# Kernel tuning notes

Hardware: AMD Instinct MI355X
Metric: run time of the kernel (lower is better)

Reference implementation:

```python
"""Two layers of a hybrid decoder trunk with parallel head groups (Hymba-style).

Each layer applies a sandwich-normalised token-mixing sub-layer and then a sandwich-normalised
squared-ReLU MLP sub-layer. The token mixer splits its width between two head groups that read
the same RMS-normalised input through ONE combined input projection:
  * RWKV-7 time mixing (16 heads x 64): data-dependent decay, in-context learning rate,
    vector-valued delta-rule state update, value residual to layer 0, output gate.
  * MoBA block-sparse causal attention (8 heads x 128, rotary theta 1e4): 256-key blocks, each
    query keeps the top-3 fully-past blocks by q . mean(k_block) plus its own block (causal).
The two group outputs are concatenated and mapped by ONE output projection.

Inputs:  x (BATCH, SEQ, D_MODEL) float32 plus per-layer weights stacked on a leading DEPTH axis
         (value-residual weights on a leading DEPTH-1 axis, used by layers 1..DEPTH-1).
Output:  (BATCH, SEQ, D_MODEL).
"""
import jax, jax.numpy as jnp
from jax import lax

D_MODEL = 2048
BATCH = 2
SEQ = 4096
DEPTH = 2

MIX_WIDTH = D_MODEL
RWKV_WIDTH = MIX_WIDTH // 2
RWKV_HEAD = 64
RWKV_HEADS = RWKV_WIDTH // RWKV_HEAD
DECAY_LORA = 64
ICLR_LORA = 64
VRES_LORA = 32
GATE_LORA = 128
ATTN_WIDTH = MIX_WIDTH - RWKV_WIDTH
ATTN_HEAD = 128
ATTN_HEADS = ATTN_WIDTH // ATTN_HEAD
MOBA_BLOCK = 256
MOBA_TOPK = 3
QUERY_CHUNK = 16
ROPE_THETA = 10000.0
D_FF = 4 * D_MODEL
NORM_EPS = 1e-6
LNX_EPS = 64e-5
N_SHIFT = 3 * RWKV_WIDTH + DECAY_LORA + ICLR_LORA + GATE_LORA
N_IN = N_SHIFT + 3 * ATTN_WIDTH


def rms_norm(x, gain):
    xf = x.astype(jnp.float32)
    y = xf * lax.rsqrt(jnp.mean(xf * xf, axis=-1, keepdims=True) + NORM_EPS)
    return (y * gain.astype(jnp.float32)).astype(x.dtype)


def token_shift(z, mu):
    prev = jnp.pad(z[:, :-1], ((0, 0), (1, 0), (0, 0)))
    return z + (prev - z) * mu


def wkv7_scan(r, w, k, v, a, b):
    bsz, _, nh, n = r.shape

    def step(state, inp):
        r_t, w_t, k_t, v_t, a_t, b_t = inp
        sa = jnp.einsum('bhij,bhj->bhi', state, a_t)
        state = (state * w_t[:, :, None, :] + sa[..., None] * b_t[:, :, None, :]
                 + v_t[..., None] * k_t[:, :, None, :])
        return state, jnp.einsum('bhij,bhj->bhi', state, r_t)

    xs = tuple(jnp.moveaxis(t, 1, 0) for t in (r, w, k, v, a, b))
    state0 = jnp.zeros((bsz, nh, n, n), jnp.float32)
    _, y = lax.scan(step, state0, xs)
    return jnp.moveaxis(y, 0, 1)


def rwkv7_mix(zs, v_first, vres, w0, w2, a0, a2, g2, k_k, k_a, r_k, lnx_g, lnx_b):
    bsz, s, _ = zs.shape
    c = RWKV_WIDTH
    f32 = jnp.float32
    r, k, v = zs[..., :c], zs[..., c:2 * c], zs[..., 2 * c:3 * c]
    o = 3 * c
    wd = zs[..., o:o + DECAY_LORA]
    o += DECAY_LORA
    ad = zs[..., o:o + ICLR_LORA]
    o += ICLR_LORA
    gd = zs[..., o:o + GATE_LORA]
    w_log = -jax.nn.softplus(-(w0 + jnp.tanh(wd) @ w2)) - 0.5
    decay = jnp.exp(-jnp.exp(w_log.astype(f32)))
    a = jax.nn.sigmoid(a0 + ad @ a2)
    g = jax.nn.sigmoid(gd) @ g2
    if vres is not None:
        vd, v0, v2 = vres
        v = v + (v_first - v) * jax.nn.sigmoid(v0 + vd @ v2)
    heads = lambda t: t.reshape(bsz, s, RWKV_HEADS, RWKV_HEAD).astype(f32)
    kk = heads(k * k_k)
    kk = kk / jnp.maximum(jnp.sqrt(jnp.sum(kk * kk, axis=-1, keepdims=True)), 1e-12)
    k = k * (1 + (a - 1) * k_a)
    rh, kh, vh, ah = heads(r), heads(k), heads(v), heads(a)
    y = wkv7_scan(rh, heads(decay), kh, vh, -kk, kk * ah)
    mu = jnp.mean(y, axis=-1, keepdims=True)
    var = jnp.mean(jnp.square(y - mu), axis=-1, keepdims=True)
    yn = ((y - mu) * lax.rsqrt(var + LNX_EPS)).reshape(bsz, s, c)
    yn = yn * lnx_g.astype(f32) + lnx_b.astype(f32)
    bonus = jnp.sum(rh * kh * r_k.astype(f32), axis=-1, keepdims=True) * vh
    out = (yn + bonus.reshape(bsz, s, c)) * g.astype(f32)
    return out.astype(zs.dtype), v


def rope(x, positions):
    half = x.shape[-1] // 2
    inv_freq = ROPE_THETA ** (-jnp.arange(half, dtype=jnp.float32) / half)
    ang = positions.astype(jnp.float32)[:, None] * inv_freq[None, :]
    cos, sin = jnp.cos(ang), jnp.sin(ang)
    xf = x.astype(jnp.float32)
    x1, x2 = xf[..., :half], xf[..., half:]
    return jnp.concatenate([x1 * cos - x2 * sin, x2 * cos + x1 * sin], axis=-1).astype(x.dtype)


def moba_attention(q, k, v):
    bsz, nh, s, dh = q.shape
    f32 = jnp.float32
    nb = -(-s // MOBA_BLOCK)
    s_pad = nb * MOBA_BLOCK
    pad = ((0, 0), (0, 0), (0, s_pad - s), (0, 0))
    q, k, v = (jnp.pad(t, pad) for t in (q, k, v))
    k_blk = k.reshape(bsz, nh, nb, MOBA_BLOCK, dh).astype(f32)
    v_blk = v.reshape(bsz, nh, nb, MOBA_BLOCK, dh).astype(f32)
    k_mean = jnp.mean(k_blk, axis=3)
    gate = jnp.einsum('bhsd,bhnd->bhsn', q.astype(f32), k_mean)
    q_blk = jnp.arange(s_pad) // MOBA_BLOCK
    past = jnp.arange(nb)[None, :] < q_blk[:, None]
    gate = jnp.where(past, gate, -jnp.inf)
    topk = min(MOBA_TOPK, nb)
    sel_score, sel_idx = lax.top_k(gate, topk)
    sel_valid = jnp.isfinite(sel_score)

    n_chunks = s_pad // QUERY_CHUNK
    scale = dh ** -0.5

    def to_chunks(t):
        t = t.reshape(bsz, nh, n_chunks, QUERY_CHUNK, *t.shape[3:])
        return jnp.moveaxis(t, 2, 0)

    b_idx = jnp.arange(bsz)[:, None, None, None]
    h_idx = jnp.arange(nh)[None, :, None, None]
    q_offs = jnp.arange(QUERY_CHUNK)
    k_offs = jnp.arange(MOBA_BLOCK)

    def attend(inp):
        c, q_c, idx_c, valid_c = inp
        start = c * QUERY_CHUNK
        own = start // MOBA_BLOCK
        k_sel = k_blk[b_idx, h_idx, idx_c]
        v_sel = v_blk[b_idx, h_idx, idx_c]
        k_own = lax.dynamic_index_in_dim(k_blk, own, axis=2, keepdims=False)
        v_own = lax.dynamic_index_in_dim(v_blk, own, axis=2, keepdims=False)
        qf = q_c.astype(f32) * scale
        s_sel = jnp.einsum('bhqd,bhqkjd->bhqkj', qf, k_sel)
        s_sel = jnp.where(valid_c[..., None], s_sel, -jnp.inf)
        s_sel = s_sel.reshape(bsz, nh, QUERY_CHUNK, topk * MOBA_BLOCK)
        s_own = jnp.einsum('bhqd,bhjd->bhqj', qf, k_own)
        q_pos = start + q_offs
        k_pos = own * MOBA_BLOCK + k_offs
        s_own = jnp.where(k_pos[None, :] <= q_pos[:, None], s_own, -jnp.inf)
        p = jax.nn.softmax(jnp.concatenate([s_sel, s_own], axis=-1), axis=-1)
        p_sel = p[..., :topk * MOBA_BLOCK].reshape(bsz, nh, QUERY_CHUNK, topk, MOBA_BLOCK)
        p_own = p[..., topk * MOBA_BLOCK:]
        o = (jnp.einsum('bhqkj,bhqkjd->bhqd', p_sel, v_sel)
             + jnp.einsum('bhqj,bhjd->bhqd', p_own, v_own))
        return o.astype(q_c.dtype)

    out = lax.map(attend, (jnp.arange(n_chunks), to_chunks(q), to_chunks(sel_idx), to_chunks(sel_valid)))
    out = jnp.moveaxis(out, 0, 2).reshape(bsz, nh, s_pad, dh)
    return out[:, :, :s]


def setup_inputs(seed: int = 0) -> dict:
    key = jax.random.key(seed)
    ks = iter(jax.random.split(key, 32))
    nrm = lambda shape, scale: jax.random.normal(next(ks), shape, jnp.float32) * scale
    gain = lambda shape: 1.0 + nrm(shape, 0.05)
    unif = lambda shape: jax.random.uniform(next(ks), shape, jnp.float32)
    L, Lv, C = DEPTH, DEPTH - 1, RWKV_WIDTH
    return {
        'x': nrm((BATCH, SEQ, D_MODEL), 1.0),
        'norm_mix_pre': gain((L, D_MODEL)),
        'norm_mix_post': gain((L, D_MODEL)),
        'norm_mlp_pre': gain((L, D_MODEL)),
        'norm_mlp_post': gain((L, D_MODEL)),
        'w_in': nrm((L, D_MODEL, N_IN), D_MODEL ** -0.5),
        'w_in_vres': nrm((Lv, D_MODEL, VRES_LORA), D_MODEL ** -0.5),
        'shift_mu': unif((L, N_SHIFT)),
        'shift_mu_vres': unif((Lv, VRES_LORA)),
        'decay_w0': nrm((L, C), 0.5),
        'decay_w2': nrm((L, DECAY_LORA, C), 0.5 * DECAY_LORA ** -0.5),
        'iclr_a0': nrm((L, C), 0.5),
        'iclr_a2': nrm((L, ICLR_LORA, C), 0.5 * ICLR_LORA ** -0.5),
        'vres_v0': nrm((Lv, C), 0.5),
        'vres_v2': nrm((Lv, VRES_LORA, C), 0.5 * VRES_LORA ** -0.5),
        'gate_g2': nrm((L, GATE_LORA, C), GATE_LORA ** -0.5),
        'k_k': 0.85 + nrm((L, C), 0.05),
        'k_a': gain((L, C)),
        'r_k': nrm((L, RWKV_HEADS, RWKV_HEAD), 0.1),
        'lnx_gain': gain((L, C)),
        'lnx_bias': nrm((L, C), 0.01),
        'w_out': nrm((L, MIX_WIDTH, D_MODEL), MIX_WIDTH ** -0.5),
        'w_up': nrm((L, D_MODEL, D_FF), D_MODEL ** -0.5),
        'w_down': nrm((L, D_FF, D_MODEL), D_FF ** -0.5),
    }


def reference(x, norm_mix_pre, norm_mix_post, norm_mlp_pre, norm_mlp_post, w_in, w_in_vres,
              shift_mu, shift_mu_vres, decay_w0, decay_w2, iclr_a0, iclr_a2, vres_v0, vres_v2,
              gate_g2, k_k, k_a, r_k, lnx_gain, lnx_bias, w_out, w_up, w_down):
    bsz, s, _ = x.shape
    positions = jnp.arange(s)
    v_first = None
    for i in range(DEPTH):
        h = rms_norm(x, norm_mix_pre[i])
        w_comb = w_in[i] if i == 0 else jnp.concatenate([w_in[i], w_in_vres[i - 1]], axis=1)
        z = h @ w_comb
        z_rwkv = token_shift(z[..., :N_SHIFT], shift_mu[i])
        z_att = z[..., N_SHIFT:N_IN]
        vres = None if i == 0 else (token_shift(z[..., N_IN:], shift_mu_vres[i - 1]),
                                    vres_v0[i - 1], vres_v2[i - 1])
        y_r, v_r = rwkv7_mix(z_rwkv, v_first, vres, decay_w0[i], decay_w2[i], iclr_a0[i], iclr_a2[i],
                             gate_g2[i], k_k[i], k_a[i], r_k[i], lnx_gain[i], lnx_bias[i])
        if i == 0:
            v_first = v_r
        qkv = z_att.reshape(bsz, s, 3, ATTN_HEADS, ATTN_HEAD)
        q = rope(jnp.transpose(qkv[:, :, 0], (0, 2, 1, 3)), positions)
        k = rope(jnp.transpose(qkv[:, :, 1], (0, 2, 1, 3)), positions)
        v = jnp.transpose(qkv[:, :, 2], (0, 2, 1, 3))
        y_a = jnp.transpose(moba_attention(q, k, v), (0, 2, 1, 3)).reshape(bsz, s, ATTN_WIDTH)
        y = jnp.concatenate([y_r, y_a], axis=-1) @ w_out[i]
        x = x + rms_norm(y, norm_mix_post[i])
        h = rms_norm(x, norm_mlp_pre[i])
        m = jnp.square(jax.nn.relu(h @ w_up[i])) @ w_down[i]
        x = x + rms_norm(m, norm_mlp_post[i])
    return x
```

## Files before the change

### kernel.hip

```cpp
#include <hip/hip_runtime.h>
#include <cstdio>
#include <cstdint>
namespace pg8 {
#define PG8_LAS __attribute__((address_space(3)))
typedef unsigned short bf16_t;
typedef short bf16x8 __attribute__((ext_vector_type(8)));
typedef float f32x4 __attribute__((ext_vector_type(4)));
typedef unsigned u32x4 __attribute__((ext_vector_type(4)));
constexpr int BM = 256, BK = 64, HALF = 128, HTB = HALF * BK * 2  , STAGE_BYTES = 8 * HTB, NXCD = 8, WGM = 8;

__host__ __device__ __forceinline__ int lds_byte(int r, int c) { const int st = (r >> 4) * 2 + (c >> 5), rr = r & 15, cc = c & 31, ob = rr * 64 + cc * 2; return st * 1024 + (ob ^ (((ob >> 9) & 1) << 5)); }
__host__ __device__ __forceinline__ void stage_rc(int b, int& R, int& C) { const int st = b / 1024, sb = b % 1024, swz = sb ^ (((sb >> 9) & 1) << 5); R = (st >> 1) * 16 + swz / 64; C = (st & 1) * 32 + (swz % 64) / 2; }
__host__ __device__ __forceinline__ int perm32(int rho) { const int n = rho >> 4, i = rho & 15; return 8 * (i >> 2) + 4 * n + (i & 3); }

struct Unit { int pm, pn; };
struct Gemm { const bf16_t* A; const bf16_t* Bt; int M, N, K; };

struct StaticOrder {
    int nM, nN, nwg, G, c;
    __host__ __device__ void init(int M, int N, int G_, int c_) { nM = M / BM; nN = N / BM; nwg = nM * nN; G = G_; c = c_; }
    __host__ __device__ bool next(int i, Unit& u) const {
        const long L = (long)i * G + c; if (L >= nwg) return false;
        int wgid = (int)L; { const int q = nwg / NXCD, r = nwg % NXCD, xcd = wgid % NXCD, off = wgid / NXCD; wgid = (xcd < r ? xcd * (q + 1) : r * (q + 1) + (xcd - r) * q) + off; }
        const int nig = WGM * nN, gid = wgid / nig, fm = gid * WGM, gsz = (nM - fm) < WGM ? (nM - fm) : WGM;
        u.pm = fm + ((wgid % nig) % gsz); u.pn = (wgid % nig) / gsz; return true;
    }
    __device__ __forceinline__ void a_ready(const Unit&) const {}
    __device__ __forceinline__ void done(const Unit&) const {}
};

__device__ __forceinline__ unsigned cvt_pk_bf16(float lo, float hi) { unsigned r; asm volatile("v_cvt_pk_bf16_f32 %0, %1, %2" : "=v"(r) : "v"(lo), "v"(hi)); return r; }
struct EpiF32 {
    static constexpr bool PERM = false, AFTER_DRAIN = false;
    float* C; int ldc;
    __device__ __forceinline__ void operator()(const f32x4 (&acc)[2][2][4][2], const Unit& u, int wr, int wc, int fr, int fq) const {
        const int row0 = u.pm * BM + wr * 64 + fr, col0 = u.pn * BM + wc * 32 + 4 * fq;
#pragma unroll
        for (int ai = 0; ai < 2; ++ai)
#pragma unroll
            for (int m = 0; m < 4; ++m) { float* rowp = C + (size_t)(row0 + ai * HALF + m * 16) * ldc + col0;
#pragma unroll
                for (int bj = 0; bj < 2; ++bj)
#pragma unroll
                    for (int n = 0; n < 2; ++n) *(f32x4*)(rowp + bj * HALF + n * 16) = acc[ai][bj][m][n]; }
    }
};
template <int ACT  > struct EpiBf16 {
    static constexpr bool PERM = true, AFTER_DRAIN = false;
    bf16_t* O; int ldc;
    __device__ __forceinline__ void operator()(const f32x4 (&acc)[2][2][4][2], const Unit& u, int wr, int wc, int fr, int fq) const {
        const int row0 = u.pm * BM + wr * 64 + fr; const int col0 = u.pn * BM + wc * 32 + 8 * fq;
#pragma unroll
        for (int ai = 0; ai < 2; ++ai)
#pragma unroll
            for (int m = 0; m < 4; ++m) { bf16_t* rowp = O + (size_t)(row0 + ai * HALF + m * 16) * ldc + col0;
#pragma unroll
                for (int bj = 0; bj < 2; ++bj) { f32x4 v0 = acc[ai][bj][m][0], v1 = acc[ai][bj][m][1];
                    if (ACT == 2) {
#pragma unroll
                        for (int e = 0; e < 4; ++e) { float a = v0[e] > 0.f ? v0[e] : 0.f; v0[e] = a * a; float b = v1[e] > 0.f ? v1[e] : 0.f; v1[e] = b * b; } }
                    u32x4 w; w.x = cvt_pk_bf16(v0[0], v0[1]); w.y = cvt_pk_bf16(v0[2], v0[3]); w.z = cvt_pk_bf16(v1[0], v1[1]); w.w = cvt_pk_bf16(v1[2], v1[3]);
                    *(u32x4*)(rowp + bj * HALF) = w; } }
    }
};

template <class Epi, class Sched, bool ALIGN_EPI = false, bool SP2 = false>
__device__ __forceinline__ void gemm_phase(PG8_LAS unsigned char* lds, const Gemm g, const Sched& S, const Epi& E, const int tid) {
    const int wid = __builtin_amdgcn_readfirstlane(tid >> 6), lane = tid & 63, wr = wid >> 2, wc = wid & 3, fr = lane & 15, fq = lane >> 4;
    const int K = g.K, nt = K / BK;
    unsigned voffA[2], voffB[2];
#pragma unroll
    for (int i = 0; i < 2; ++i) { int R, C; stage_rc(tid * 16 + i * 8192, R, C); const int Rb = Epi::PERM ? ((R & ~31) + perm32(R & 31)) : R;
        voffA[i] = (unsigned)(R * K + C) * 2u; voffB[i] = (unsigned)(Rb * K + C) * 2u; }
    const size_t kstep = (size_t)(BK * 2);
    const size_t hstep = (size_t)HALF * K * 2;
    const size_t tstep = 2 * hstep;
    const unsigned ldsw = (unsigned)wid * 1024u;
    const int aoff = lds_byte(wr * 64 + fr, fq * 8), boff = lds_byte(wc * 32 + fr, fq * 8);
#define PG8_SA(b, h) (((b) * 2 + (h)) * HTB)
#define PG8_SB(b, h) ((4 + (b) * 2 + (h)) * HTB)
#define PG8_STAGE(bufoff, gbase, voff) do { _Pragma("unroll") for (int _i = 0; _i < 2; ++_i) \
        __builtin_amdgcn_global_load_lds((const unsigned*)((const char*)(gbase) + (voff)[_i]), (PG8_LAS unsigned*)(lds + (bufoff) + ldsw + _i * 8192), 16, 0, 0); } while (0)
#define PG8_LDA(dst, b, h) do { _Pragma("unroll") for (int m = 0; m < 4; ++m) _Pragma("unroll") for (int k = 0; k < 2; ++k) dst[m][k] = *(const PG8_LAS bf16x8*)(lds + PG8_SA(b, h) + aoff + m * 2048 + k * 1024); } while (0)
#define PG8_LDB(dst, b, h) do { _Pragma("unroll") for (int n = 0; n < 2; ++n) _Pragma("unroll") for (int k = 0; k < 2; ++k) dst[n][k] = *(const PG8_LAS bf16x8*)(lds + PG8_SB(b, h) + boff + n * 2048 + k * 1024); } while (0)
#define PG8_MMA(ai, bj, At, Bt) do { __builtin_amdgcn_s_setprio(1); _Pragma("unroll") for (int m = 0; m < 4; ++m) _Pragma("unroll") for (int n = 0; n < 2; ++n) _Pragma("unroll") for (int k = 0; k < 2; ++k) \
        acc[ai][bj][m][n] = __builtin_amdgcn_mfma_f32_16x16x32_bf16(Bt[n][k], At[m][k], acc[ai][bj][m][n], 0, 0, 0); __builtin_amdgcn_s_setprio(0); } while (0)
#define PG8_WAIT_V(n) asm volatile("s_waitcnt vmcnt(" #n ")" ::: "memory")
#define PG8_WAIT_L(n) asm volatile("s_waitcnt lgkmcnt(" #n ")" ::: "memory")
#define PG8_BAR __builtin_amdgcn_s_barrier()
#define PG8_SCHED __builtin_amdgcn_sched_barrier(0)
    Unit cur, nxt; int ui = 0;
    if (!S.next(0, cur)) return;
    f32x4 acc[2][2][4][2];
#pragma unroll
    for (int a = 0; a < 2; ++a)
#pragma unroll
        for (int b = 0; b < 2; ++b)
#pragma unroll
            for (int m = 0; m < 4; ++m)
#pragma unroll
                for (int n = 0; n < 2; ++n) acc[a][b][m][n] = (f32x4){0.f, 0.f, 0.f, 0.f};
    bf16x8 At[4][2], B0[2][2], B1[2][2];
    const char* cA = (const char*)g.A + (size_t)cur.pm * tstep; const char* cB = (const char*)g.Bt + (size_t)cur.pn * tstep;
    S.a_ready(cur);
    if constexpr (SP2) {
        PG8_STAGE(PG8_SB(0, 0), cB, voffB); PG8_STAGE(PG8_SB(0, 1), cB + hstep, voffB); PG8_STAGE(PG8_SA(0, 0), cA, voffA); PG8_STAGE(PG8_SA(0, 1), cA + hstep, voffA);
        if (wr == 1) PG8_BAR;
        PG8_WAIT_V(2); PG8_BAR;
        PG8_STAGE(PG8_SB(1, 0), cB + kstep, voffB); PG8_STAGE(PG8_SA(1, 0), cA + kstep, voffA); PG8_STAGE(PG8_SB(1, 1), cB + hstep + kstep, voffB);
        PG8_WAIT_V(6); PG8_BAR;
    } else {
        PG8_STAGE(PG8_SB(0, 0), cB, voffB); PG8_STAGE(PG8_SA(0, 0), cA, voffA); PG8_STAGE(PG8_SB(0, 1), cB + hstep, voffB); PG8_STAGE(PG8_SA(0, 1), cA + hstep, voffA);
        if (wr == 1) PG8_BAR;
        PG8_WAIT_V(4); PG8_BAR;
        PG8_STAGE(PG8_SB(1, 0), cB + kstep, voffB); PG8_STAGE(PG8_SA(1, 0), cA + kstep, voffA); PG8_STAGE(PG8_SB(1, 1), cB + hstep + kstep, voffB);
        PG8_WAIT_V(6); PG8_BAR;
    }
    for (;;) {
        const bool has_next = S.next(ui + 1, nxt);
        const char* nA = has_next ? (const char*)g.A + (size_t)nxt.pm * tstep : cA; const char* nB = has_next ? (const char*)g.Bt + (size_t)nxt.pn * tstep : cB;
        for (int t = 0; t < nt; t += 2) {
            const bool last = (t == nt - 2);
            const char* a1 = cA + (size_t)(t + 1) * kstep;
            const char* a2 = last ? nA : cA + (size_t)(t + 2) * kstep; const char* b2 = last ? nB : cB + (size_t)(t + 2) * kstep;
            const char* a3 = a2 + kstep; const char* b3 = b2 + kstep;
            if (last && has_next) S.a_ready(nxt);
            if constexpr (SP2) {
            PG8_LDB(B0, 0, 0); PG8_LDB(B1, 0, 1); PG8_SCHED; PG8_LDA(At, 0, 0); PG8_STAGE(PG8_SA(1, 1), a1 + hstep, voffA);
            PG8_WAIT_V(8); PG8_WAIT_L(0); PG8_BAR; PG8_MMA(0, 0, At, B0); PG8_MMA(0, 1, At, B1); PG8_BAR; PG8_SCHED;
            PG8_LDA(At, 0, 1); PG8_STAGE(PG8_SB(0, 0), b2, voffB); PG8_STAGE(PG8_SB(0, 1), b2 + hstep, voffB); PG8_STAGE(PG8_SA(0, 0), a2, voffA);
            PG8_WAIT_V(8); PG8_WAIT_L(0); PG8_BAR; PG8_MMA(1, 0, At, B0); PG8_MMA(1, 1, At, B1); PG8_BAR; PG8_SCHED;
            PG8_LDB(B0, 1, 0); PG8_LDB(B1, 1, 1); PG8_SCHED; PG8_LDA(At, 1, 0); PG8_STAGE(PG8_SA(0, 1), a2 + hstep, voffA);
            PG8_WAIT_V(8); PG8_WAIT_L(0); PG8_BAR; PG8_MMA(0, 0, At, B0); PG8_MMA(0, 1, At, B1); PG8_BAR; PG8_SCHED;
            PG8_LDA(At, 1, 1); PG8_STAGE(PG8_SB(1, 0), b3, voffB); PG8_STAGE(PG8_SB(1, 1), b3 + hstep, voffB); PG8_STAGE(PG8_SA(1, 0), a3, voffA);
            PG8_WAIT_V(8); PG8_WAIT_L(0); PG8_BAR; PG8_MMA(1, 0, At, B0); PG8_MMA(1, 1, At, B1); PG8_BAR; PG8_SCHED;
            } else {
            PG8_LDB(B0, 0, 0); PG8_SCHED; PG8_LDA(At, 0, 0); PG8_STAGE(PG8_SA(1, 1), a1 + hstep, voffA);
            PG8_WAIT_L(8); PG8_BAR; PG8_WAIT_L(0); PG8_MMA(0, 0, At, B0); PG8_BAR; PG8_SCHED;
            PG8_LDB(B1, 0, 1); PG8_STAGE(PG8_SB(0, 0), b2, voffB);
            PG8_BAR; PG8_WAIT_L(0); PG8_MMA(0, 1, At, B1); PG8_BAR;
            PG8_LDA(At, 0, 1); PG8_STAGE(PG8_SA(0, 0), a2, voffA);
            PG8_BAR; PG8_WAIT_L(0); PG8_MMA(1, 0, At, B0); PG8_BAR; PG8_SCHED;
            PG8_STAGE(PG8_SB(0, 1), b2 + hstep, voffB);
            PG8_WAIT_V(6); PG8_BAR; PG8_MMA(1, 1, At, B1); PG8_BAR;
            PG8_LDB(B0, 1, 0); PG8_SCHED; PG8_LDA(At, 1, 0); PG8_STAGE(PG8_SA(0, 1), a2 + hstep, voffA);
            PG8_WAIT_L(8); PG8_BAR; PG8_WAIT_L(0); PG8_MMA(0, 0, At, B0); PG8_BAR; PG8_SCHED;
            PG8_LDB(B1, 1, 1); PG8_STAGE(PG8_SB(1, 0), b3, voffB);
            PG8_BAR; PG8_WAIT_L(0); PG8_MMA(0, 1, At, B1); PG8_BAR;
            PG8_LDA(At, 1, 1); PG8_STAGE(PG8_SA(1, 0), a3, voffA);
            PG8_BAR; PG8_WAIT_L(0); PG8_MMA(1, 0, At, B0); PG8_BAR; PG8_SCHED;
            PG8_STAGE(PG8_SB(1, 1), b3 + hstep, voffB);
            PG8_WAIT_V(6); PG8_BAR; PG8_MMA(1, 1, At, B1); PG8_BAR;
            }
        }
        if constexpr (ALIGN_EPI) { if (wr == 0) PG8_BAR; }
        if constexpr (!Epi::AFTER_DRAIN) { E(acc, cur, wr, wc, fr, fq); S.done(cur); }
        if (!has_next) break;
#pragma unroll
        for (int a = 0; a < 2; ++a)
#pragma unroll
            for (int b = 0; b < 2; ++b)
#pragma unroll
                for (int m = 0; m < 4; ++m)
#pragma unroll
                    for (int n = 0; n < 2; ++n) acc[a][b][m][n] = (f32x4){0.f, 0.f, 0.f, 0.f};
        cur = nxt; cA = nA; cB = nB; ++ui;
        if constexpr (ALIGN_EPI) { if (wr == 1) PG8_BAR; }
    }
    PG8_WAIT_V(0);
    if constexpr (!ALIGN_EPI) { if (wr == 0) PG8_BAR; }
    PG8_BAR;
    if constexpr (Epi::AFTER_DRAIN) { E.fused(acc, cur, wr, wc, fr, fq, lds, wid, lane); S.done(cur); }
#undef PG8_SA
#undef PG8_SB
#undef PG8_STAGE
#undef PG8_LDA
#undef PG8_LDB
#undef PG8_MMA
#undef PG8_WAIT_V
#undef PG8_WAIT_L
#undef PG8_BAR
#undef PG8_SCHED
}
}

#define GAS __attribute__((address_space(1)))
#define LAS __attribute__((address_space(3)))
typedef unsigned short bf16;
typedef unsigned v4u __attribute__((ext_vector_type(4)));
typedef unsigned v2u __attribute__((ext_vector_type(2)));
typedef float f32x4 __attribute__((ext_vector_type(4)));
typedef float f32x16 __attribute__((ext_vector_type(16)));
typedef short bf16x8 __attribute__((ext_vector_type(8)));
typedef GAS unsigned gu32;
#define RLX_AGENT __ATOMIC_RELAXED, __HIP_MEMORY_SCOPE_AGENT
#define LDS_WAIT() asm volatile("s_waitcnt lgkmcnt(0)" ::: "memory")
#define VM_WAIT() asm volatile("s_waitcnt vmcnt(0)" ::: "memory")

constexpr int NWAVES = 8, NTHR = 512;
constexpr int BATCH = 2, SEQ = 4096, T = BATCH * SEQ, D = 2048, C = 1024, NH = 16, HD = 64;
constexpr int AH = 8, AD = 128, MB = 256, NBLK = SEQ / MB;
constexpr int NSHIFT = 3328, NIN = 6400, NZ = 6656, FF = 8192;
constexpr int ZQ = 3328, ZK = 4352, ZV = 5376, ZVD = 6400;
constexpr int DEPTH = 2;
constexpr float NORM_EPS = 1e-6f, LNX_EPS = 64e-5f;

constexpr size_t MiB = 1u << 20;
constexpr size_t WS_CTL = 0, CTL_ZERO_BYTES = 1 * MiB;
constexpr size_t WS_WIN = 1 * MiB, WS_WOUT = 27 * MiB, WS_WUP = 35 * MiB, WS_WDN = 67 * MiB;
constexpr size_t WS_VF = 99 * MiB;
constexpr size_t WS_HN = 131 * MiB;
constexpr size_t WS_YC = 163 * MiB;
constexpr size_t WS_Z = 195 * MiB;
constexpr size_t WS_XL = 299 * MiB;
constexpr size_t WS_LW = 304 * MiB;
constexpr size_t WS_ROPE = 323 * MiB;
constexpr size_t WS_SV = 325 * MiB;
constexpr size_t WS_SG = 341 * MiB;
constexpr size_t WS_AQ = 357 * MiB, WS_AK = 373 * MiB, WS_AVT = 389 * MiB;
constexpr size_t WS_KM = 405 * MiB;
constexpr size_t WS_CHUNK = 406 * MiB;
constexpr size_t WS_U = 195 * MiB;
constexpr size_t WS_Y2 = 195 * MiB;
constexpr size_t WS_M = 131 * MiB;
constexpr size_t WS_END = 502 * MiB;
constexpr int CW_BAR = 4096;

constexpr int RING_BYTES = 147456;
constexpr int LDSCTL_OFF = RING_BYTES, MISC_OFF = LDSCTL_OFF + 320;
constexpr int LDS_BYTES = RING_BYTES + 1024;
constexpr int PTAB_OFF = MISC_OFF + 128;

__device__ __forceinline__ unsigned f2bf(float f) { unsigned u = __builtin_bit_cast(unsigned, f); return (u + 0x7fffu + ((u >> 16) & 1u)) >> 16; }
__device__ __forceinline__ unsigned pk2(float lo, float hi) { return f2bf(lo) | (f2bf(hi) << 16); }
__device__ __forceinline__ float bf2f(unsigned short b) { return __builtin_bit_cast(float, (unsigned)b << 16); }
__device__ __forceinline__ float bflo(unsigned w) { return __builtin_bit_cast(float, w << 16); }
__device__ __forceinline__ float bfhi(unsigned w) { return __builtin_bit_cast(float, w & 0xffff0000u); }

#define XB_TMO      128
#define XB_XCNT(j)  (256  + 64 * (j))
#define XB_XSUB(j)  (1280 + 64 * (j))
#define XB_XGEN(j)  (2304 + 64 * (j))
#define XB_TOP      3328
#define XB_TOPGEN   3392
#define XCD_BAR_WORDS 3456
#define XB_SPIN_CAP (1u << 20)
__device__ __forceinline__ unsigned xb_ld(unsigned* p)              { return __hip_atomic_load(p, __ATOMIC_RELAXED, __HIP_MEMORY_SCOPE_AGENT); }
__device__ __forceinline__ unsigned xb_add(unsigned* p, unsigned v) { return __hip_atomic_fetch_add(p, v, __ATOMIC_RELAXED, __HIP_MEMORY_SCOPE_AGENT); }
__device__ __forceinline__ unsigned xb_xcc_id() { return (unsigned)__builtin_amdgcn_s_getreg((3 << 11) | 20) & 0xFu; }
#define XB_SPIN(cond, bar) do { unsigned _sp = 0; while (cond) { __builtin_amdgcn_s_sleep(1); \
    if ((++_sp & 255u) == 0u) { if (xb_ld(&(bar)[XB_TMO])) break; if (_sp > XB_SPIN_CAP) { atomicAdd(&(bar)[XB_TMO], 1u); break; } } } } while (0)
struct XcdBarrier { unsigned* bar; unsigned x; volatile LAS unsigned* st; };
__device__ __forceinline__ XcdBarrier xcd_barrier_post(unsigned* bar, volatile LAS unsigned* st) {
    XcdBarrier b; b.bar = bar; b.x = xb_xcc_id(); b.st = st;
    if (threadIdx.x == 0) (void)xb_add(&bar[XB_XCNT(b.x)], 1u);
    return b;
}
__device__ __forceinline__ void xcd_barrier_complete(unsigned* bar, unsigned x, unsigned& nloc, unsigned& nx) {
    const unsigned G = gridDim.x * gridDim.y * gridDim.z;
    unsigned sum, cnt, mine, sp = 0u;
    for (;;) {
        sum = 0u; cnt = 0u; mine = 0u;
#pragma unroll
        for (unsigned j = 0; j < 16; ++j) { const unsigned c = xb_ld(&bar[XB_XCNT(j)]); sum += c; cnt += (c > 0u) ? 1u : 0u; mine = (j == x) ? c : mine; }
        if (sum == G) break;
        __builtin_amdgcn_s_sleep(1);
        if ((++sp & 255u) == 0u) { if (xb_ld(&bar[XB_TMO])) break; if (sp > XB_SPIN_CAP) { atomicAdd(&bar[XB_TMO], 1u); break; } }
    }
    nloc = mine > 0u ? mine : 1u; nx = cnt > 0u ? cnt : 1u;
}
__device__ __forceinline__ void xcd_barrier(const XcdBarrier& b) {
    asm volatile("s_waitcnt vmcnt(0)" ::: "memory");
    __syncthreads();
    if (threadIdx.x == 0) {
        unsigned* bar = b.bar;
        __builtin_amdgcn_s_waitcnt(0);
        unsigned nloc = b.st[0], nx = b.st[1];
        if (nloc == 0u) { xcd_barrier_complete(bar, b.x, nloc, nx); b.st[0] = nloc; b.st[1] = nx; }
        const unsigned old = xb_add(&bar[XB_XSUB(b.x)], 1u);
        const unsigned gen = old / nloc;
        if (old + 1u == (gen + 1u) * nloc) {
            __builtin_amdgcn_fence(__ATOMIC_RELEASE, "agent");
            asm volatile("s_waitcnt vmcnt(0)" ::: "memory");
            const unsigned og = xb_add(&bar[XB_TOP], 1u);
            const unsigned tg = og / nx;
            if (og + 1u == (tg + 1u) * nx) xb_add(&bar[XB_TOPGEN], 1u);
            else XB_SPIN(xb_ld(&bar[XB_TOPGEN]) == tg, bar);
            __builtin_amdgcn_fence(__ATOMIC_ACQUIRE, "agent");
            xb_add(&bar[XB_XGEN(b.x)], 1u);
            asm volatile("s_waitcnt vmcnt(0)" ::: "memory");
        } else {
            XB_SPIN(xb_ld(&bar[XB_XGEN(b.x)]) == gen, bar);
            __builtin_amdgcn_fence(__ATOMIC_ACQUIRE, "agent");
            asm volatile("s_waitcnt vmcnt(0)" ::: "memory");
        }
    }
    __syncthreads();
}

struct Frame {
    LAS unsigned char* lds;
    volatile LAS unsigned* MISC;
    gu32* ctl;
    int tid, lane, wave, vcu, G, bx;
    float* out;
    unsigned char* ws;
};
enum { I_X = 0, I_NMIXPRE, I_NMIXPOST, I_NMLPPRE, I_NMLPPOST, I_WIN, I_WINV, I_MU, I_MUV, I_W0, I_W2, I_A0, I_A2, I_V0, I_V2, I_G2, I_KK, I_KA, I_RK, I_LNG, I_LNB, I_WOUT, I_WUP, I_WDN };

__device__ __forceinline__ const float* inp_(const Frame& F, int i) {
    const unsigned long long v = *(const LAS unsigned long long*)(F.lds + PTAB_OFF + 8 * i);
    const unsigned lo = __builtin_amdgcn_readfirstlane((unsigned)v), hi = __builtin_amdgcn_readfirstlane((unsigned)(v >> 32));
    return (const float*)(((unsigned long long)hi << 32) | lo);
}
#define INP(i) inp_(F, (i))
#define DPP_ADD(v, ctrl) ((v) + __builtin_bit_cast(float, __builtin_amdgcn_update_dpp(0, __builtin_bit_cast(int, (v)), (ctrl), 0xF, 0xF, true)))
__device__ __forceinline__ float wave_sum(float v) {
    v = DPP_ADD(v, 0xB1);
    v = DPP_ADD(v, 0x4E);
    v = DPP_ADD(v, 0x141);
    v = DPP_ADD(v, 0x140);
    v += __shfl_xor(v, 16); v += __shfl_xor(v, 32);
    return v;
}
__device__ __forceinline__ void transpose_item(const float* W, int K, int N, bf16* WT, int row_off, LAS float* scr, int item, int lane) {
    const int nblk = N / 32, kb = item / nblk, nb = item % nblk, k0 = 64 * kb, n0 = 32 * nb;
#pragma unroll 8
    for (int i = 0; i < 32; ++i) { const int kk = 2 * i + (lane >> 5); scr[kk * 33 + (lane & 31)] = W[(size_t)(k0 + kk) * N + n0 + (lane & 31)]; }
    LDS_WAIT(); asm volatile("" ::: "memory");
    const int c = lane & 7;
#pragma unroll
    for (int j = 0; j < 4; ++j) { const int n = (lane >> 3) + 8 * j; const LAS float* s = scr + (8 * c) * 33 + n;
        v4u o; o.x = pk2(s[0 * 33], s[1 * 33]); o.y = pk2(s[2 * 33], s[3 * 33]); o.z = pk2(s[4 * 33], s[5 * 33]); o.w = pk2(s[6 * 33], s[7 * 33]);
        *(GAS v4u*)(WT + (size_t)(row_off + n0 + n) * K + k0 + 8 * c) = o; }
    LDS_WAIT(); asm volatile("" ::: "memory");
}
__device__ __forceinline__ void rmsnorm_row_to_bf16(const float* xrow, const float* gain, bf16* orow, int lane) {
    const GAS f32x4* xr = (const GAS f32x4*)xrow + lane; const GAS f32x4* gr = (const GAS f32x4*)gain + lane;
    f32x4 v[8]; float s = 0.f;
#pragma unroll
    for (int j = 0; j < 8; ++j) { v[j] = xr[64 * j]; s += (v[j].x * v[j].x + v[j].y * v[j].y) + (v[j].z * v[j].z + v[j].w * v[j].w); }
    const float rs = 1.0f / sqrtf(wave_sum(s) * (1.f / D) + NORM_EPS);
    GAS v2u* o8 = (GAS v2u*)orow + lane;
#pragma unroll
    for (int j = 0; j < 8; ++j) { const f32x4 g = gr[64 * j]; v2u w; w.x = pk2(v[j].x * rs * g.x, v[j].y * rs * g.y); w.y = pk2(v[j].z * rs * g.z, v[j].w * rs * g.w); o8[64 * j] = w; }
}
__device__ __forceinline__ void ph_convert(Frame& F, int L) {
    LAS float* scr = (LAS float*)(F.lds + F.wave * 16384);
    const int gw = F.vcu * NWAVES + F.wave, NGW = F.G * NWAVES;
    bf16* WinT = (bf16*)(F.ws + WS_WIN); bf16* WoutT = (bf16*)(F.ws + WS_WOUT); bf16* WupT = (bf16*)(F.ws + WS_WUP); bf16* WdnT = (bf16*)(F.ws + WS_WDN);
    constexpr int I_IN = (D / 64) * (NIN / 32), I_VR = (D / 64), I_OUT = (D / 64) * (D / 32), I_UP = (D / 64) * (FF / 32), I_DN = (FF / 64) * (D / 32);
    const int nvr = (L > 0) ? I_VR : 0;
    const int NITEMS = I_IN + nvr + I_OUT + I_UP + I_DN;
    for (int it = gw; it < NITEMS; it += NGW) {
        int r = it;
        if (r < I_IN) { transpose_item(INP(I_WIN) + (size_t)L * D * NIN, D, NIN, WinT, 0, scr, r, F.lane); continue; } r -= I_IN;
        if (r < nvr) { transpose_item(INP(I_WINV) + (size_t)(L - 1) * D * 32, D, 32, WinT, NIN, scr, r, F.lane); continue; } r -= nvr;
        if (r < I_OUT) { transpose_item(INP(I_WOUT) + (size_t)L * D * D, D, D, WoutT, 0, scr, r, F.lane); continue; } r -= I_OUT;
        if (r < I_UP) { transpose_item(INP(I_WUP) + (size_t)L * D * FF, D, FF, WupT, 0, scr, r, F.lane); continue; } r -= I_UP;
        transpose_item(INP(I_WDN) + (size_t)L * FF * D, FF, D, WdnT, 0, scr, r, F.lane);
    }
    if (L > 0) {
        const int gt = F.vcu * NTHR + F.tid, NGT = F.G * NTHR;
        for (int i = gt; i < (NZ - NIN - 32) * (D / 8); i += NGT) *(GAS v4u*)(WinT + (size_t)(NIN + 32) * D + (size_t)i * 8) = (v4u){0u, 0u, 0u, 0u};
    }
    {
        bf16* W2T = (bf16*)(F.ws + WS_LW); bf16* A2T = W2T + C * 64; bf16* G2T = A2T + C * 64; bf16* V2T = G2T + C * 128;
        for (int it = gw; it < 32 + 32 + 64; it += NGW) {
            if (it < 32) transpose_item(INP(I_W2) + (size_t)L * 64 * C, 64, C, W2T, 0, scr, it, F.lane);
            else if (it < 64) transpose_item(INP(I_A2) + (size_t)L * 64 * C, 64, C, A2T, 0, scr, it - 32, F.lane);
            else transpose_item(INP(I_G2) + (size_t)L * 128 * C, 128, C, G2T, 0, scr, it - 64, F.lane);
        }
        const int gt = F.vcu * NTHR + F.tid, NGT = F.G * NTHR;
        if (L > 0) { const float* v2 = INP(I_V2) + (size_t)(L - 1) * 32 * C; for (int i = gt; i < 32 * C; i += NGT) { const int cch = i >> 5, k = i & 31; V2T[i] = (bf16)f2bf(v2[(size_t)k * C + cch]); } }
        if (L == 0) { float* RC = (float*)(F.ws + WS_ROPE); float* RS = RC + SEQ * 64;
            for (int i = gt; i < SEQ * 64; i += NGT) { const int pos = i >> 6, d = i & 63; const float inv_freq = exp2f(-(float)d * (13.287712379549449f / 64.0f)); float sn, cs; sincosf((float)pos * inv_freq, &sn, &cs); RC[i] = cs; RS[i] = sn; } }
    }
    if (L == 0) {
        bf16* HN = (bf16*)(F.ws + WS_HN);
        for (int m = gw; m < T; m += NGW) rmsnorm_row_to_bf16(INP(I_X) + (size_t)m * D, INP(I_NMIXPRE), HN + (size_t)m * D, F.lane);
    }
}
__device__ __forceinline__ void ph_resnorm(Frame& F, const float* y, const float* xin, const float* gA, const float* gB, float* xout, bf16* hn) {
    const int gw = F.vcu * NWAVES + F.wave, NGW = F.G * NWAVES;
    for (int m = gw; m < T; m += NGW) {
        const GAS f32x4* yr = (const GAS f32x4*)(y + (size_t)m * D) + F.lane; const GAS f32x4* xr = (const GAS f32x4*)(xin + (size_t)m * D) + F.lane;
        const GAS f32x4* ga = (const GAS f32x4*)gA + F.lane;
        f32x4 v[8]; float s = 0.f;
#pragma unroll
        for (int j = 0; j < 8; ++j) { v[j] = yr[64 * j]; s += (v[j].x * v[j].x + v[j].y * v[j].y) + (v[j].z * v[j].z + v[j].w * v[j].w); }
        const float rs = 1.0f / sqrtf(wave_sum(s) * (1.f / D) + NORM_EPS);
        float s2 = 0.f;
        GAS f32x4* xo = (GAS f32x4*)(xout + (size_t)m * D) + F.lane;
#pragma unroll
        for (int j = 0; j < 8; ++j) { const f32x4 g = ga[64 * j]; const f32x4 x = xr[64 * j];
            v[j].x = x.x + v[j].x * rs * g.x; v[j].y = x.y + v[j].y * rs * g.y; v[j].z = x.z + v[j].z * rs * g.z; v[j].w = x.w + v[j].w * rs * g.w;
            xo[64 * j] = v[j]; s2 += (v[j].x * v[j].x + v[j].y * v[j].y) + (v[j].z * v[j].z + v[j].w * v[j].w); }
        if (gB) {
            const float rs2 = 1.0f / sqrtf(wave_sum(s2) * (1.f / D) + NORM_EPS);
            const GAS f32x4* gb = (const GAS f32x4*)gB + F.lane; GAS v2u* o8 = (GAS v2u*)(hn + (size_t)m * D) + F.lane;
#pragma unroll
            for (int j = 0; j < 8; ++j) { const f32x4 g = gb[64 * j]; v2u w; w.x = pk2(v[j].x * rs2 * g.x, v[j].y * rs2 * g.y); w.y = pk2(v[j].z * rs2 * g.z, v[j].w * rs2 * g.w); o8[64 * j] = w; }
        }
    }
}
__device__ __forceinline__ float sigmoidf_(float x) { return 1.0f / (1.0f + __expf(-x)); }
__device__ __forceinline__ float softplusf_(float x) { return fmaxf(x, 0.f) + log1pf(__expf(-fabsf(x))); }

__device__ __forceinline__ void prep_xl_items(Frame& F, int L) {
    const bf16* Z = (const bf16*)(F.ws + WS_Z); bf16* XL = (bf16*)(F.ws + WS_XL);
    const float* mu = INP(I_MU) + (size_t)L * NSHIFT; const float* muv = INP(I_MUV) + (size_t)(L > 0 ? L - 1 : 0) * 32;
    const int gt = F.vcu * NTHR + F.tid, NGT = F.G * NTHR;
    for (int it = gt; it < T * 36; it += NGT) {
        const int t = it / 36, j8 = it - t * 36, s = t & (SEQ - 1);
        v4u o = (v4u){0u, 0u, 0u, 0u};
        if (j8 < 32 || L > 0) {
            const int col = (j8 < 32) ? (3072 + 8 * j8) : (ZVD + 8 * (j8 - 32));
            const float* mup = (j8 < 32) ? (mu + col) : (muv + 8 * (j8 - 32));
            const v4u zc = *(const GAS v4u*)(Z + (size_t)t * NZ + col);
            v4u zp = (v4u){0u, 0u, 0u, 0u}; if (s) zp = *(const GAS v4u*)(Z + (size_t)(t - 1) * NZ + col);
            const f32x4 m0 = *(const GAS f32x4*)mup, m1 = *(const GAS f32x4*)(mup + 4);
            float f[8];
#pragma unroll
            for (int q = 0; q < 4; ++q) { const float c0 = bflo(zc[q]), c1 = bfhi(zc[q]), p0 = bflo(zp[q]), p1 = bfhi(zp[q]);
                const float ma = (q < 2) ? m0[2 * q] : m1[2 * q - 4], mb = (q < 2) ? m0[2 * q + 1] : m1[2 * q - 3];
                f[2 * q] = c0 + (p0 - c0) * ma; f[2 * q + 1] = c1 + (p1 - c1) * mb; }
            if (j8 < 8) {
#pragma unroll
                for (int q = 0; q < 8; ++q) f[q] = tanhf(f[q]);
            } else if (j8 >= 16 && j8 < 32) {
#pragma unroll
                for (int q = 0; q < 8; ++q) f[q] = sigmoidf_(f[q]);
            }
            o = (v4u){pk2(f[0], f[1]), pk2(f[2], f[3]), pk2(f[4], f[5]), pk2(f[6], f[7])};
        }
        *(GAS v4u*)(XL + (size_t)t * 288 + 8 * j8) = o;
    }
}
constexpr float QSC = 0.08838834764831845f * 1.4426950408889634f;
__device__ __forceinline__ void prep_attn_unit(Frame& F, int u) {
    const bf16* Z = (const bf16*)(F.ws + WS_Z);
    bf16* AQ = (bf16*)(F.ws + WS_AQ); bf16* AKp = (bf16*)(F.ws + WS_AK); float* KM = (float*)(F.ws + WS_KM);
    const float* RC = (const float*)(F.ws + WS_ROPE); const float* RS = RC + SEQ * 64;
    const int b = u / (NBLK * AH), rem = u % (NBLK * AH), blk = rem / AH, h = rem % AH;
    const int tid = F.tid, d = 8 * (tid & 7), tg = tid >> 3;
    const int tb = b * SEQ + blk * MB;
    LAS float* red = (LAS float*)F.lds;
    __syncthreads();
    float ks[16];
#pragma unroll
    for (int q = 0; q < 16; ++q) ks[q] = 0.f;
#pragma unroll
    for (int i = 0; i < 4; ++i) {
        const int tok = tg + 64 * i; const int pos = blk * MB + tok; const size_t t = (size_t)(tb + tok);
        const f32x4 c0 = *(const GAS f32x4*)(RC + pos * 64 + d), c1 = *(const GAS f32x4*)(RC + pos * 64 + d + 4);
        const f32x4 s0 = *(const GAS f32x4*)(RS + pos * 64 + d), s1 = *(const GAS f32x4*)(RS + pos * 64 + d + 4);
        const v4u ql = *(const GAS v4u*)(Z + t * NZ + ZQ + h * AD + d), qh = *(const GAS v4u*)(Z + t * NZ + ZQ + h * AD + 64 + d);
        const v4u kl = *(const GAS v4u*)(Z + t * NZ + ZK + h * AD + d), kh = *(const GAS v4u*)(Z + t * NZ + ZK + h * AD + 64 + d);
        float qlo[8], qhi[8], klo[8], khi[8];
#pragma unroll
        for (int q = 0; q < 4; ++q) { qlo[2 * q] = bflo(ql[q]); qlo[2 * q + 1] = bfhi(ql[q]); qhi[2 * q] = bflo(qh[q]); qhi[2 * q + 1] = bfhi(qh[q]);
            klo[2 * q] = bflo(kl[q]); klo[2 * q + 1] = bfhi(kl[q]); khi[2 * q] = bflo(kh[q]); khi[2 * q + 1] = bfhi(kh[q]); }
        float oq1[8], oq2[8], ok1[8], ok2[8];
#pragma unroll
        for (int q = 0; q < 8; ++q) { const float cs = (q < 4) ? c0[q] : c1[q - 4], sn = (q < 4) ? s0[q] : s1[q - 4];
            oq1[q] = (qlo[q] * cs - qhi[q] * sn) * QSC; oq2[q] = (qhi[q] * cs + qlo[q] * sn) * QSC; ok1[q] = klo[q] * cs - khi[q] * sn; ok2[q] = khi[q] * cs + klo[q] * sn;
            ks[q] += ok1[q]; ks[8 + q] += ok2[q]; }
        *(GAS v4u*)(AQ + t * C + h * AD + d) = (v4u){pk2(oq1[0], oq1[1]), pk2(oq1[2], oq1[3]), pk2(oq1[4], oq1[5]), pk2(oq1[6], oq1[7])};
        *(GAS v4u*)(AQ + t * C + h * AD + 64 + d) = (v4u){pk2(oq2[0], oq2[1]), pk2(oq2[2], oq2[3]), pk2(oq2[4], oq2[5]), pk2(oq2[6], oq2[7])};
        *(GAS v4u*)(AKp + t * C + h * AD + d) = (v4u){pk2(ok1[0], ok1[1]), pk2(ok1[2], ok1[3]), pk2(ok1[4], ok1[5]), pk2(ok1[6], ok1[7])};
        *(GAS v4u*)(AKp + t * C + h * AD + 64 + d) = (v4u){pk2(ok2[0], ok2[1]), pk2(ok2[2], ok2[3]), pk2(ok2[4], ok2[5]), pk2(ok2[6], ok2[7])};
    }
    *(LAS f32x4*)(red + tg * 128 + d) = (f32x4){ks[0], ks[1], ks[2], ks[3]}; *(LAS f32x4*)(red + tg * 128 + d + 4) = (f32x4){ks[4], ks[5], ks[6], ks[7]};
    *(LAS f32x4*)(red + tg * 128 + 64 + d) = (f32x4){ks[8], ks[9], ks[10], ks[11]}; *(LAS f32x4*)(red + tg * 128 + 64 + d + 4) = (f32x4){ks[12], ks[13], ks[14], ks[15]};
    __syncthreads();
    if (tid < 128) { float s = 0.f;
#pragma unroll 8
        for (int w = 0; w < 64; ++w) s += red[w * 128 + tid];
        KM[((size_t)(b * AH + h) * NBLK + blk) * AD + tid] = s * (1.0f / MB); }
}
__device__ __forceinline__ void ph_prep(Frame& F, int L) {
    prep_xl_items(F, L);
    for (int u = F.vcu; u < BATCH * NBLK * AH; u += F.G) prep_attn_unit(F, u);
}

typedef short bf16x4 __attribute__((ext_vector_type(4)));
constexpr int NCHK = SEQ / 64;
constexpr int NUNIT = BATCH * NH * NCHK;
constexpr int CP = 144, MATB = 64 * CP;
constexpr int L_ARA = 0, L_ARR = MATB, L_BKB = 2 * MATB, L_BKK = 3 * MATB, L_AT = 4 * MATB, L_BT = 5 * MATB, L_KT = 6 * MATB, L_VT = 7 * MATB;
constexpr int L_AAB = 8 * MATB, L_AAK = 9 * MATB, L_ARB = 10 * MATB, L_ARK = 11 * MATB, L_ND = 12 * MATB, L_TB = L_ND + 4096;
constexpr int XLP = 592;
constexpr int L_XL = 8 * MATB, L_LW = L_XL + 64 * XLP, L_LA = L_LW + 16384, L_LV = L_LA + 8192, L_SEG = L_LV + 8192, L_GL = L_SEG + 2048;
static_assert(L_TB + 2048 <= L_SEG && L_GL + 256 <= RING_BYTES, "wkv LDS map");
constexpr int L_W2T = L_ARA, L_PT = L_BKB, L_QT = L_BKK;
constexpr size_t WS_CM = WS_CHUNK, WS_CG = WS_CM + (size_t)NUNIT * 8192, WS_CRY = WS_CG + (size_t)NUNIT * 16384, WS_CYC = WS_CRY + (size_t)NUNIT * 8192;
static_assert(WS_CYC + (size_t)NUNIT * 16384 <= WS_END, "chunk outputs");
constexpr size_t WS_CS = WS_HN;
constexpr size_t WS_BON = WS_HN + (size_t)NUNIT * 8192;
static_assert(WS_BON + (size_t)T * NH * 4 <= WS_YC, "HN region");

__device__ __forceinline__ f32x4 mfma32(bf16x8 a, bf16x8 b, f32x4 c) { return __builtin_amdgcn_mfma_f32_16x16x32_bf16(a, b, c, 0, 0, 0); }
__device__ __forceinline__ f32x4 mfma16(bf16x4 a, bf16x4 b, f32x4 c) { return __builtin_amdgcn_mfma_f32_16x16x16bf16_1k(a, b, c, 0, 0, 0); }
__device__ __forceinline__ v2u pk4(f32x4 v) { v2u w; w.x = pk2(v[0], v[1]); w.y = pk2(v[2], v[3]); return w; }

__device__ __forceinline__ void wkv_r1_unit(Frame& F, int L, int unit) {
    const int c = unit % NCHK, bh = unit / NCHK, h = bh % NH, b = bh / NH;
    const int tid = F.tid, lane = F.lane, w = F.wave, fr = lane & 15, g = lane >> 4;
    LAS unsigned char* lds = F.lds;
    const bf16* Z = (const bf16*)(F.ws + WS_Z);
    const size_t tok0 = (size_t)b * SEQ + (size_t)c * 64;
    __syncthreads();
    { const bf16* XLg = (const bf16*)(F.ws + WS_XL) + tok0 * 288;
      for (int idx = tid; idx < 64 * 36; idx += NTHR) { const int row = idx / 36, ch = idx - row * 36;
          *(LAS v4u*)(lds + L_XL + row * XLP + ch * 16) = *(const GAS v4u*)(XLg + row * 288 + ch * 8); } }
    __syncthreads();
    {
        const int nt = w & 3, mt0 = 2 * (w >> 2), cl = 16 * nt + fr, ch = h * HD + cl;
        const bf16* W2T = (const bf16*)(F.ws + WS_LW); const bf16* A2T = W2T + C * 64; const bf16* G2T = A2T + C * 64; const bf16* V2T = G2T + C * 128;
        bf16* SG = (bf16*)(F.ws + WS_SG);
        const float w0c = INP(I_W0)[(size_t)L * C + ch], a0c = INP(I_A0)[(size_t)L * C + ch];
        const LAS unsigned char* xa0 = lds + L_XL + (16 * mt0 + fr) * XLP + g * 16; const LAS unsigned char* xa1 = xa0 + 16 * XLP;
        {
            const bf16x8 b0 = *(const GAS bf16x8*)(W2T + (size_t)ch * 64 + 8 * g), b1 = *(const GAS bf16x8*)(W2T + (size_t)ch * 64 + 32 + 8 * g);
            f32x4 c0 = (f32x4){0.f, 0.f, 0.f, 0.f}, c1 = c0;
            c0 = mfma32(*(const LAS bf16x8*)(xa0), b0, c0); c0 = mfma32(*(const LAS bf16x8*)(xa0 + 64), b1, c0);
            c1 = mfma32(*(const LAS bf16x8*)(xa1), b0, c1); c1 = mfma32(*(const LAS bf16x8*)(xa1 + 64), b1, c1);
#pragma unroll
            for (int i = 0; i < 4; ++i) { const float wl0 = -softplusf_(-(c0[i] + w0c)) - 0.5f, wl1 = -softplusf_(-(c1[i] + w0c)) - 0.5f;
                ((LAS float*)(lds + L_LW))[(16 * mt0 + 4 * g + i) * 64 + cl] = -__expf(wl0); ((LAS float*)(lds + L_LW))[(16 * mt0 + 16 + 4 * g + i) * 64 + cl] = -__expf(wl1); }
        }
        {
            const bf16x8 b0 = *(const GAS bf16x8*)(A2T + (size_t)ch * 64 + 8 * g), b1 = *(const GAS bf16x8*)(A2T + (size_t)ch * 64 + 32 + 8 * g);
            f32x4 c0 = (f32x4){0.f, 0.f, 0.f, 0.f}, c1 = c0;
            c0 = mfma32(*(const LAS bf16x8*)(xa0 + 128), b0, c0); c0 = mfma32(*(const LAS bf16x8*)(xa0 + 192), b1, c0);
            c1 = mfma32(*(const LAS bf16x8*)(xa1 + 128), b0, c1); c1 = mfma32(*(const LAS bf16x8*)(xa1 + 192), b1, c1);
#pragma unroll
            for (int i = 0; i < 4; ++i) { ((LAS unsigned short*)(lds + L_LA))[(16 * mt0 + 4 * g + i) * 64 + cl] = (unsigned short)f2bf(sigmoidf_(c0[i] + a0c));
                ((LAS unsigned short*)(lds + L_LA))[(16 * mt0 + 16 + 4 * g + i) * 64 + cl] = (unsigned short)f2bf(sigmoidf_(c1[i] + a0c)); }
        }
        {
            f32x4 c0 = (f32x4){0.f, 0.f, 0.f, 0.f}, c1 = c0;
#pragma unroll
            for (int ks = 0; ks < 4; ++ks) { const bf16x8 bb = *(const GAS bf16x8*)(G2T + (size_t)ch * 128 + 32 * ks + 8 * g);
                c0 = mfma32(*(const LAS bf16x8*)(xa0 + 256 + 64 * ks), bb, c0); c1 = mfma32(*(const LAS bf16x8*)(xa1 + 256 + 64 * ks), bb, c1); }
#pragma unroll
            for (int i = 0; i < 4; ++i) { SG[(tok0 + 16 * mt0 + 4 * g + i) * C + ch] = (bf16)f2bf(c0[i]); SG[(tok0 + 16 * mt0 + 16 + 4 * g + i) * C + ch] = (bf16)f2bf(c1[i]); }
        }
        if (L > 0) {
            const float v0c = INP(I_V0)[(size_t)(L - 1) * C + ch];
            const bf16x8 b0 = *(const GAS bf16x8*)(V2T + (size_t)ch * 32 + 8 * g);
            f32x4 c0 = (f32x4){0.f, 0.f, 0.f, 0.f}, c1 = c0;
            c0 = mfma32(*(const LAS bf16x8*)(xa0 + 512), b0, c0); c1 = mfma32(*(const LAS bf16x8*)(xa1 + 512), b0, c1);
#pragma unroll
            for (int i = 0; i < 4; ++i) { ((LAS unsigned short*)(lds + L_LV))[(16 * mt0 + 4 * g + i) * 64 + cl] = (unsigned short)f2bf(sigmoidf_(c0[i] + v0c));
                ((LAS unsigned short*)(lds + L_LV))[(16 * mt0 + 16 + 4 * g + i) * 64 + cl] = (unsigned short)f2bf(sigmoidf_(c1[i] + v0c)); }
        }
    }
    __syncthreads();
    {
        const int sg = w, j = lane, ch = h * HD + j;
        const float* mu = INP(I_MU) + (size_t)L * NSHIFT;
        const float mur = mu[ch], muk = mu[C + ch], muv = mu[2 * C + ch];
        const float kkc = INP(I_KK)[(size_t)L * C + ch], kac = INP(I_KA)[(size_t)L * C + ch], rkj = INP(I_RK)[(size_t)L * C + ch];
        float* VF = (float*)(F.ws + WS_VF); bf16* SVg = (bf16*)(F.ws + WS_SV);
        const size_t tokA = tok0 + 8 * sg;
        float zpr = 0.f, zpk = 0.f, zpv = 0.f;
        if (c != 0 || sg != 0) { const bf16* zp = Z + (tokA - 1) * NZ; zpr = bf2f(zp[ch]); zpk = bf2f(zp[C + ch]); zpv = bf2f(zp[2 * C + ch]); }
        float lw[8], cum[8], rf[8], kf[8], kkf[8], af[8]; unsigned vb[8];
#pragma unroll
        for (int e = 0; e < 8; ++e) {
            const bf16* zc = Z + (tokA + e) * NZ; const int t = 8 * sg + e;
            const float zr = bf2f(zc[ch]), zk = bf2f(zc[C + ch]), zv = bf2f(zc[2 * C + ch]);
            const float r = zr + (zpr - zr) * mur, k = zk + (zpk - zk) * muk; float v = zv + (zpv - zv) * muv;
            zpr = zr; zpk = zk; zpv = zv;
            lw[e] = ((const LAS float*)(lds + L_LW))[t * 64 + j];
            const float a = bf2f(((const LAS unsigned short*)(lds + L_LA))[t * 64 + j]);
            const size_t o = (tokA + e) * C + ch;
            if (L == 0) VF[o] = v; else { const float sv = bf2f(((const LAS unsigned short*)(lds + L_LV))[t * 64 + j]); v = v + (VF[o] - v) * sv; }
            vb[e] = f2bf(v); SVg[o] = (bf16)vb[e];
            float kk = k * kkc; const float ss = wave_sum(kk * kk); kk = kk / fmaxf(sqrtf(ss), 1e-12f);
            rf[e] = r; kf[e] = k * (1.f + (a - 1.f) * kac); kkf[e] = kk; af[e] = a;
        }
        float run = 0.f;
#pragma unroll
        for (int e = 0; e < 8; ++e) { run += lw[e]; cum[e] = run; }
        LAS float* seg = (LAS float*)(lds + L_SEG);
        seg[sg * 64 + j] = run;
        __syncthreads();
        float off = 0.f, tot = 0.f;
#pragma unroll
        for (int s2 = 0; s2 < 8; ++s2) { const float v = seg[s2 * 64 + j]; tot += v; off += (s2 < sg) ? v : 0.f; }
        if (sg == 0) ((LAS float*)(lds + L_GL))[j] = __expf(tot);
        unsigned at8[4], bt8[4], kt8[4], vt8[4];
        float* BON = (float*)(F.ws + WS_BON);
#pragma unroll
        for (int e = 0; e < 8; ++e) {
            const float cu = cum[e] + off, ce = cu - lw[e];
            const float eC = __expf(cu), eE = __expf(ce), eN = __expf(-cu);
            const unsigned At = f2bf(-kkf[e] * eE), Rt = f2bf(rf[e] * eC), Bt = f2bf(kkf[e] * af[e] * eN), Kt = f2bf(kf[e] * eN);
            const int t = 8 * sg + e;
            *(LAS unsigned short*)(lds + L_ARA + t * CP + j * 2) = (unsigned short)At;
            *(LAS unsigned short*)(lds + L_ARR + t * CP + j * 2) = (unsigned short)Rt;
            *(LAS unsigned short*)(lds + L_BKB + t * CP + j * 2) = (unsigned short)Bt;
            *(LAS unsigned short*)(lds + L_BKK + t * CP + j * 2) = (unsigned short)Kt;
            if (e & 1) { at8[e >> 1] |= At << 16; bt8[e >> 1] |= Bt << 16; kt8[e >> 1] |= Kt << 16; vt8[e >> 1] |= vb[e] << 16; }
            else { at8[e >> 1] = At; bt8[e >> 1] = Bt; kt8[e >> 1] = Kt; vt8[e >> 1] = vb[e]; }
            const float bs = wave_sum(rf[e] * kf[e] * rkj);
            if (j == 0) BON[(tok0 + t) * NH + h] = bs;
        }
        *(LAS v4u*)(lds + L_AT + j * CP + sg * 16) = (v4u){at8[0], at8[1], at8[2], at8[3]};
        *(LAS v4u*)(lds + L_BT + j * CP + sg * 16) = (v4u){bt8[0], bt8[1], bt8[2], bt8[3]};
        *(LAS v4u*)(lds + L_KT + j * CP + sg * 16) = (v4u){kt8[0], kt8[1], kt8[2], kt8[3]};
        *(LAS v4u*)(lds + L_VT + j * CP + sg * 16) = (v4u){vt8[0], vt8[1], vt8[2], vt8[3]};
    }
    __syncthreads();
    {
        const int tq = w & 3; const bool isA = w < 4;
        const LAS unsigned char* Bsrc = lds + (isA ? L_ARA : L_ARR) + (16 * tq + fr) * CP + g * 16;
        const bf16x8 b0 = *(const LAS bf16x8*)Bsrc, b1 = *(const LAS bf16x8*)(Bsrc + 64);
        const int t = 16 * tq + fr;
#pragma unroll
        for (int mt = 0; mt < 8; ++mt) {
            const int sq = mt & 3; const bool isB = mt < 4;
            f32x4 acc = (f32x4){0.f, 0.f, 0.f, 0.f};
            if (sq <= tq) {
                const LAS unsigned char* Asrc = lds + (isB ? L_BKB : L_BKK) + (16 * sq + fr) * CP + g * 16;
                acc = mfma32(*(const LAS bf16x8*)Asrc, b0, acc);
                acc = mfma32(*(const LAS bf16x8*)(Asrc + 64), b1, acc);
            }
            const int s0 = 16 * sq + 4 * g;
#pragma unroll
            for (int i = 0; i < 4; ++i) { const bool keep = isA ? (s0 + i < t) : (s0 + i <= t); acc[i] = keep ? acc[i] : 0.f; }
            const int dst = isB ? (isA ? L_AAB : L_ARB) : (isA ? L_AAK : L_ARK);
            *(LAS v2u*)(lds + dst + t * CP + s0 * 2) = pk4(acc);
            if (isA && isB && sq == tq) *(LAS f32x4*)(lds + L_ND + tq * 1024 + fr * 64 + g * 16) = acc;
        }
    }
    __syncthreads();
    if (w == 0) {
        const int bi = lane >> 4, cc = lane & 15;
        const LAS float* Nb = (const LAS float*)(lds + L_ND + bi * 1024);
        float x[16];
#pragma unroll
        for (int r = 0; r < 16; ++r) {
            float acc = (r == cc) ? 1.f : 0.f;
#pragma unroll
            for (int kq = 0; kq < (r + 3) / 4; ++kq) { const f32x4 n4 = *(const LAS f32x4*)(Nb + r * 16 + 4 * kq);
#pragma unroll
                for (int z = 0; z < 4; ++z) if (4 * kq + z < r) acc += n4[z] * x[4 * kq + z]; }
            x[r] = acc;
            *(LAS unsigned short*)(lds + L_TB + bi * 512 + r * 32 + cc * 2) = (unsigned short)f2bf(acc);
        }
    } else {
        for (int ti = w - 1; ti < 16; ti += 7) {
            const int mt = ti >> 2, nt = ti & 3;
            const LAS unsigned char* Asrc = lds + L_AAK + (16 * mt + fr) * CP + g * 16;
            const LAS unsigned char* Bsrc = lds + L_VT + (16 * nt + fr) * CP + g * 16;
            f32x4 acc = (f32x4){0.f, 0.f, 0.f, 0.f};
            acc = mfma32(*(const LAS bf16x8*)Asrc, *(const LAS bf16x8*)Bsrc, acc);
            acc = mfma32(*(const LAS bf16x8*)(Asrc + 64), *(const LAS bf16x8*)(Bsrc + 64), acc);
            *(LAS v2u*)(lds + L_W2T + (16 * nt + fr) * CP + (16 * mt + 4 * g) * 2) = pk4(acc);
        }
    }
    __syncthreads();
    {
        const LAS unsigned char* rhs = lds + (w < 4 ? L_AT : L_W2T) + (16 * (w & 3) + fr) * CP;
        LAS unsigned char* xout = lds + (w < 4 ? L_PT : L_QT) + (16 * (w & 3) + fr) * CP;
        bf16x4 X[4];
#pragma unroll
        for (int bq = 0; bq < 4; ++bq) {
            const v2u rv = *(const LAS v2u*)(rhs + (16 * bq + 4 * g) * 2);
            f32x4 y = (f32x4){bflo(rv.x), bfhi(rv.x), bflo(rv.y), bfhi(rv.y)};
#pragma unroll
            for (int kb = 0; kb < bq; ++kb) {
                const bf16x4 nf = *(const LAS bf16x4*)(lds + L_AAB + (16 * bq + fr) * CP + (16 * kb + 4 * g) * 2);
                y = mfma16(nf, X[kb], y);
            }
            const v2u yb = pk4(y);
            const bf16x4 tf = *(const LAS bf16x4*)(lds + L_TB + bq * 512 + fr * 32 + g * 8);
            const f32x4 xr = mfma16(tf, __builtin_bit_cast(bf16x4, yb), (f32x4){0.f, 0.f, 0.f, 0.f});
            const v2u xb = pk4(xr);
            X[bq] = __builtin_bit_cast(bf16x4, xb);
            *(LAS v2u*)(xout + (16 * bq + 4 * g) * 2) = xb;
        }
    }
    __syncthreads();
    {
        const int nt = w & 3;
        const LAS float* GL = (const LAS float*)(lds + L_GL);
        if (w < 4) {
            const LAS unsigned char* Bb = lds + L_BT + (16 * nt + fr) * CP + g * 16;
            const bf16x8 bb0 = *(const LAS bf16x8*)Bb, bb1 = *(const LAS bf16x8*)(Bb + 64);
            const LAS unsigned char* Bq = lds + L_QT + (16 * nt + fr) * CP + g * 16;
            const bf16x8 bq0 = *(const LAS bf16x8*)Bq, bq1 = *(const LAS bf16x8*)(Bq + 64);
            const LAS unsigned char* Bv = lds + L_VT + (16 * nt + fr) * CP + g * 16;
            const bf16x8 bv0 = *(const LAS bf16x8*)Bv, bv1 = *(const LAS bf16x8*)(Bv + 64);
            const int jn = 16 * nt + fr; const float glj = GL[jn];
            bf16* Mg = (bf16*)(F.ws + WS_CM) + (size_t)unit * 4096;
            float* Gg = (float*)(F.ws + WS_CG) + (size_t)unit * 4096;
#pragma unroll
            for (int mt = 0; mt < 4; ++mt) {
                const LAS unsigned char* Ap = lds + L_PT + (16 * mt + fr) * CP + g * 16;
                f32x4 acc = (f32x4){0.f, 0.f, 0.f, 0.f};
                acc = mfma32(*(const LAS bf16x8*)Ap, bb0, acc); acc = mfma32(*(const LAS bf16x8*)(Ap + 64), bb1, acc);
#pragma unroll
                for (int i = 0; i < 4; ++i) acc[i] = glj * (acc[i] + ((16 * mt + 4 * g + i == jn) ? 1.f : 0.f));
                *(GAS v2u*)(Mg + jn * 64 + 16 * mt + 4 * g) = pk4(acc);
                const LAS unsigned char* Ab = lds + L_BT + (16 * mt + fr) * CP + g * 16;
                const LAS unsigned char* Ak = lds + L_KT + (16 * mt + fr) * CP + g * 16;
                f32x4 ga = (f32x4){0.f, 0.f, 0.f, 0.f};
                ga = mfma32(*(const LAS bf16x8*)Ab, bq0, ga); ga = mfma32(*(const LAS bf16x8*)(Ab + 64), bq1, ga);
                ga = mfma32(*(const LAS bf16x8*)Ak, bv0, ga); ga = mfma32(*(const LAS bf16x8*)(Ak + 64), bv1, ga);
                const f32x4 gl4 = *(const LAS f32x4*)(GL + 16 * mt + 4 * g);
                ga = ga * gl4;
                *(GAS f32x4*)(Gg + ((nt * 4 + mt) * 64 + lane) * 4) = ga;
            }
        } else {
            const LAS unsigned char* Bb = lds + L_ARB + (16 * nt + fr) * CP + g * 16;
            const bf16x8 bb0 = *(const LAS bf16x8*)Bb, bb1 = *(const LAS bf16x8*)(Bb + 64);
            const LAS unsigned char* Bk = lds + L_ARK + (16 * nt + fr) * CP + g * 16;
            const bf16x8 bk0 = *(const LAS bf16x8*)Bk, bk1 = *(const LAS bf16x8*)(Bk + 64);
            const int tn = 16 * nt + fr;
            bf16* Ryg = (bf16*)(F.ws + WS_CRY) + (size_t)unit * 4096;
            float* Ycg = (float*)(F.ws + WS_CYC) + (size_t)unit * 4096;
#pragma unroll
            for (int mt = 0; mt < 4; ++mt) {
                const LAS unsigned char* Ap = lds + L_PT + (16 * mt + fr) * CP + g * 16;
                const v2u rv = *(const LAS v2u*)(lds + L_ARR + tn * CP + (16 * mt + 4 * g) * 2);
                f32x4 acc = (f32x4){bflo(rv.x), bfhi(rv.x), bflo(rv.y), bfhi(rv.y)};
                acc = mfma32(*(const LAS bf16x8*)Ap, bb0, acc); acc = mfma32(*(const LAS bf16x8*)(Ap + 64), bb1, acc);
                *(GAS v2u*)(Ryg + tn * 64 + 16 * mt + 4 * g) = pk4(acc);
                const LAS unsigned char* Aq = lds + L_QT + (16 * mt + fr) * CP + g * 16;
                const LAS unsigned char* Av = lds + L_VT + (16 * mt + fr) * CP + g * 16;
                f32x4 ya = (f32x4){0.f, 0.f, 0.f, 0.f};
                ya = mfma32(*(const LAS bf16x8*)Aq, bb0, ya); ya = mfma32(*(const LAS bf16x8*)(Aq + 64), bb1, ya);
                ya = mfma32(*(const LAS bf16x8*)Av, bk0, ya); ya = mfma32(*(const LAS bf16x8*)(Av + 64), bk1, ya);
                *(GAS f32x4*)(Ycg + ((mt * 4 + nt) * 64 + lane) * 4) = ya;
            }
        }
    }
}
__device__ __forceinline__ void wkv_r2_wave(Frame& F, int bh, int nt) {
    const int lane = F.lane, fr = lane & 15, g = lane >> 4;
    const bf16* Mg = (const bf16*)(F.ws + WS_CM) + (size_t)bh * NCHK * 4096;
    const float* Gg = (const float*)(F.ws + WS_CG) + (size_t)bh * NCHK * 4096;
    bf16* Sg = (bf16*)(F.ws + WS_CS) + (size_t)bh * NCHK * 4096;
    f32x4 S[4];
#pragma unroll
    for (int mt = 0; mt < 4; ++mt) S[mt] = (f32x4){0.f, 0.f, 0.f, 0.f};
    v2u mA[4][2][2]; f32x4 gC[4];
#define R2_LOAD(cidx) do { const bf16* Mc_ = Mg + (size_t)(cidx) * 4096; const float* Gc_ = Gg + (size_t)(cidx) * 4096; \
        _Pragma("unroll") for (int mt = 0; mt < 4; ++mt) { gC[mt] = *(const GAS f32x4*)(Gc_ + ((nt * 4 + mt) * 64 + lane) * 4); \
            _Pragma("unroll") for (int ks = 0; ks < 2; ++ks) { const bf16* mp = Mc_ + (16 * mt + fr) * 64 + 32 * ks + 4 * g; mA[mt][ks][0] = *(const GAS v2u*)mp; mA[mt][ks][1] = *(const GAS v2u*)(mp + 16); } } } while (0)
    R2_LOAD(0);
    for (int c = 0; c < NCHK; ++c) {
        v2u sb[4];
#pragma unroll
        for (int mt = 0; mt < 4; ++mt) { sb[mt] = pk4(S[mt]); *(GAS v2u*)(Sg + (size_t)c * 4096 + (16 * nt + fr) * 64 + 16 * mt + 4 * g) = sb[mt]; }
        const bf16x8 bf0 = __builtin_bit_cast(bf16x8, (v4u){sb[0].x, sb[0].y, sb[1].x, sb[1].y});
        const bf16x8 bf1 = __builtin_bit_cast(bf16x8, (v4u){sb[2].x, sb[2].y, sb[3].x, sb[3].y});
        f32x4 Sn[4];
#pragma unroll
        for (int mt = 0; mt < 4; ++mt) {
            const bf16x8 a0 = __builtin_bit_cast(bf16x8, (v4u){mA[mt][0][0].x, mA[mt][0][0].y, mA[mt][0][1].x, mA[mt][0][1].y});
            const bf16x8 a1 = __builtin_bit_cast(bf16x8, (v4u){mA[mt][1][0].x, mA[mt][1][0].y, mA[mt][1][1].x, mA[mt][1][1].y});
            Sn[mt] = mfma32(a0, bf0, gC[mt]); Sn[mt] = mfma32(a1, bf1, Sn[mt]);
        }
        if (c + 1 < NCHK) R2_LOAD(c + 1);
#pragma unroll
        for (int mt = 0; mt < 4; ++mt) S[mt] = Sn[mt];
    }
#undef R2_LOAD
}
__device__ __forceinline__ void wkv_r3_wave(Frame& F, int L, int unit) {
    const int c = unit % NCHK, bh = unit / NCHK, h = bh % NH, b = bh / NH;
    const int lane = F.lane, fr = lane & 15, g = lane >> 4;
    const bf16* Sg = (const bf16*)(F.ws + WS_CS) + (size_t)unit * 4096;
    const bf16* Ryg = (const bf16*)(F.ws + WS_CRY) + (size_t)unit * 4096;
    const float* Ycg = (const float*)(F.ws + WS_CYC) + (size_t)unit * 4096;
    const bf16* SV = (const bf16*)(F.ws + WS_SV); const bf16* SG = (const bf16*)(F.ws + WS_SG); const float* BON = (const float*)(F.ws + WS_BON);
    bf16* YC = (bf16*)(F.ws + WS_YC);
    const float* lg = INP(I_LNG) + (size_t)L * C + h * HD; const float* lb = INP(I_LNB) + (size_t)L * C + h * HD;
    const size_t tok0 = (size_t)b * SEQ + (size_t)c * 64;
    bf16x8 sa[4][2];
#pragma unroll
    for (int mt = 0; mt < 4; ++mt)
#pragma unroll
        for (int ks = 0; ks < 2; ++ks) sa[mt][ks] = *(const GAS bf16x8*)(Sg + (16 * mt + fr) * 64 + 32 * ks + 8 * g);
    f32x4 lgv[4], lbv[4];
#pragma unroll
    for (int mt = 0; mt < 4; ++mt) { lgv[mt] = *(const GAS f32x4*)(lg + 16 * mt + 4 * g); lbv[mt] = *(const GAS f32x4*)(lb + 16 * mt + 4 * g); }
#pragma unroll
    for (int nt = 0; nt < 4; ++nt) {
        const int t = 16 * nt + fr;
        const bf16x8 rb0 = *(const GAS bf16x8*)(Ryg + t * 64 + 8 * g), rb1 = *(const GAS bf16x8*)(Ryg + t * 64 + 32 + 8 * g);
        f32x4 y[4]; float s = 0.f;
#pragma unroll
        for (int mt = 0; mt < 4; ++mt) {
            f32x4 acc = *(const GAS f32x4*)(Ycg + ((mt * 4 + nt) * 64 + lane) * 4);
            acc = mfma32(sa[mt][0], rb0, acc); acc = mfma32(sa[mt][1], rb1, acc);
            y[mt] = acc; s += (acc[0] + acc[1]) + (acc[2] + acc[3]);
        }
        s += __shfl_xor(s, 16); s += __shfl_xor(s, 32);
        const float mean = s * (1.f / HD); float q = 0.f;
#pragma unroll
        for (int mt = 0; mt < 4; ++mt) { y[mt] = y[mt] - mean; q += (y[mt][0] * y[mt][0] + y[mt][1] * y[mt][1]) + (y[mt][2] * y[mt][2] + y[mt][3] * y[mt][3]); }
        q += __shfl_xor(q, 16); q += __shfl_xor(q, 32);
        const float rstd = 1.0f / sqrtf(q * (1.f / HD) + LNX_EPS);
        const float bon = BON[(tok0 + t) * NH + h];
#pragma unroll
        for (int mt = 0; mt < 4; ++mt) {
            const size_t o = (tok0 + t) * C + h * HD + 16 * mt + 4 * g;
            const v2u vv = *(const GAS v2u*)(SV + o), gg = *(const GAS v2u*)(SG + o);
            f32x4 r;
            r[0] = (y[mt][0] * rstd * lgv[mt][0] + lbv[mt][0] + bon * bflo(vv.x)) * bflo(gg.x);
            r[1] = (y[mt][1] * rstd * lgv[mt][1] + lbv[mt][1] + bon * bfhi(vv.x)) * bfhi(gg.x);
            r[2] = (y[mt][2] * rstd * lgv[mt][2] + lbv[mt][2] + bon * bflo(vv.y)) * bflo(gg.y);
            r[3] = (y[mt][3] * rstd * lgv[mt][3] + lbv[mt][3] + bon * bfhi(vv.y)) * bfhi(gg.y);
            *(GAS v2u*)(YC + (tok0 + t) * D + h * HD + 16 * mt + 4 * g) = pk4(r);
        }
    }
}

__device__ __forceinline__ int crow(int r, int hi) { return (r & 3) + 8 * (r >> 2) + 4 * hi; }
typedef short s16x4 __attribute__((ext_vector_type(4)));
typedef float f32x2_t __attribute__((ext_vector_type(2))); typedef __bf16 bf16x2_t __attribute__((ext_vector_type(2)));
__device__ __forceinline__ unsigned cvtpk(float lo, float hi) { f32x2_t v = {lo, hi}; bf16x2_t b = __builtin_convertvector(v, bf16x2_t); return __builtin_bit_cast(unsigned, b); }
__device__ __forceinline__ s16x4 vtr(const LAS unsigned char* p) { return __builtin_bit_cast(s16x4, __builtin_amdgcn_ds_read_tr16_b64_v4i16((LAS s16x4*)p)); }
constexpr float ATT_THR = 6.0f;
constexpr int A_KB = 0, A_VB = 65536, A_KM = 131072;
__device__ __forceinline__ void attn2_unit(Frame& F, int b, int h, int qb, int half) {
    const bf16* AQ = (const bf16*)(F.ws + WS_AQ); const bf16* AKp = (const bf16*)(F.ws + WS_AK); const bf16* Z = (const bf16*)(F.ws + WS_Z); const float* KM = (const float*)(F.ws + WS_KM);
    bf16* YC = (bf16*)(F.ws + WS_YC);
    const int tid = F.tid, lane = F.lane, w = F.wave, qg = w & 3, kvh = w >> 2, r32 = lane & 31, hi = lane >> 5;
    LAS unsigned char* lds = F.lds;
    const size_t tb = (size_t)b * SEQ; const int q0w = qb * MB + 128 * half + 32 * qg;
    __syncthreads();
    for (int i = tid; i < NBLK * AD; i += NTHR) { const float v = KM[(size_t)(b * AH + h) * NBLK * AD + i]; const unsigned hb = f2bf(v); const float rem = v - __builtin_bit_cast(float, hb << 16);
        ((LAS unsigned short*)(lds + A_KM))[i] = (unsigned short)hb; ((LAS unsigned short*)(lds + A_KM + 4096))[i] = (unsigned short)f2bf(rem); }
    bf16x8 qr[8];
    { const bf16* Qp = AQ + (tb + q0w + r32) * C + h * AD + hi * 8;
#pragma unroll
      for (int d0 = 0; d0 < 8; ++d0) qr[d0] = *(const GAS bf16x8*)(Qp + d0 * 16); }
    const int n_own = half ? 2 : 1, NS = n_own + 2 * qb;
    const bf16* Kg = AKp + tb * C + h * AD; const bf16* Vg = Z + tb * NZ + ZV + h * AD;
#define STEP_KB(si) (((si) < n_own) ? (qb * MB + 128 * (si)) : ((((si) - n_own) >> 1) * MB + 128 * (((si) - n_own) & 1)))
    const int dl_r = lane >> 4, dl_cs = lane & 15;
#define ATT_LOAD(si, bi) do { const int kb_ = STEP_KB(si); _Pragma("unroll") for (int i_ = 0; i_ < 4; ++i_) { const int pi_ = w + 8 * i_; const int row_ = 4 * pi_ + dl_r; \
        __builtin_amdgcn_global_load_lds((const GAS unsigned*)(Kg + (size_t)(kb_ + row_) * C + ((dl_cs ^ (row_ & 15)) << 3)), (LAS unsigned*)(lds + A_KB + (bi) * 32768 + pi_ * 1024), 16, 0, 0); \
        __builtin_amdgcn_global_load_lds((const GAS unsigned*)(Vg + (size_t)(kb_ + row_) * NZ + ((dl_cs ^ ((row_ & 3) << 2)) << 3)), (LAS unsigned*)(lds + A_VB + (bi) * 32768 + pi_ * 1024), 16, 0, 0); } } while (0)
    ATT_LOAD(0, 0);
    __syncthreads();
    unsigned selmask;
    {
        f32x16 ga = (f32x16){0.f};
        const bool rowok = r32 < 16;
#pragma unroll
        for (int d0 = 0; d0 < 8; ++d0) {
            const LAS unsigned char* kp = lds + A_KM + (r32 & 15) * 256 + d0 * 32 + hi * 16;
            bf16x8 ah = *(const LAS bf16x8*)kp, al = *(const LAS bf16x8*)(kp + 4096);
            if (!rowok) { ah = (bf16x8){0, 0, 0, 0, 0, 0, 0, 0}; al = ah; }
            ga = __builtin_amdgcn_mfma_f32_32x32x16_bf16(ah, qr[d0], ga, 0, 0, 0);
            ga = __builtin_amdgcn_mfma_f32_32x32x16_bf16(al, qr[d0], ga, 0, 0, 0);
        }
        float gt[16];
#pragma unroll
        for (int r = 0; r < 4; ++r) { const float o0 = __shfl_xor(ga[r], 32), o1 = __shfl_xor(ga[4 + r], 32);
            gt[r] = hi ? o0 : ga[r]; gt[4 + r] = hi ? ga[r] : o0; gt[8 + r] = hi ? o1 : ga[4 + r]; gt[12 + r] = hi ? ga[4 + r] : o1; }
        float g1 = -INFINITY, g2 = -INFINITY, g3 = -INFINITY; int i1 = 0, i2 = 0, i3 = 0;
#pragma unroll
        for (int n = 0; n < 16; ++n) { if (n < qb) { const float g = gt[n];
            if (g > g1) { g3 = g2; i3 = i2; g2 = g1; i2 = i1; g1 = g; i1 = n; }
            else if (g > g2) { g3 = g2; i3 = i2; g2 = g; i2 = n; }
            else if (g > g3) { g3 = g; i3 = n; } } }
        selmask = (qb <= 3) ? ((1u << qb) - 1u) : ((1u << i1) | (1u << i2) | (1u << i3));
    }
    f32x16 O[4];
#pragma unroll
    for (int dt = 0; dt < 4; ++dt) O[dt] = (f32x16){0.f};
    float m_run = -1e30f, l_run = 0.f;
    VM_WAIT();
    __syncthreads();
    const int qpos = q0w + r32;
    const int trq = (lane & 15) >> 2, trp = lane & 3, trg = (lane >> 4) & 1;
    for (int si = 0; si < NS; ++si) {
        if (si + 1 < NS) ATT_LOAD(si + 1, (si + 1) & 1);
        const bool own = si < n_own;
        const int kt = STEP_KB(si) + 64 * kvh;
        const bool skip = own && (kt > q0w + 31);
        if (!skip) {
            const LAS unsigned char* kb_ = lds + A_KB + (si & 1) * 32768 + (64 * kvh) * 256;
            const LAS unsigned char* vb_ = lds + A_VB + (si & 1) * 32768 + (64 * kvh) * 256;
            f32x16 p[2];
#pragma unroll
            for (int kb2 = 0; kb2 < 2; ++kb2) {
                f32x16 acc = (f32x16){0.f};
                const int row = 32 * kb2 + r32;
#pragma unroll
                for (int d0 = 0; d0 < 8; ++d0) {
                    const bf16x8 kf = *(const LAS bf16x8*)(kb_ + row * 256 + (((2 * d0 + hi) ^ (row & 15)) << 4));
                    acc = __builtin_amdgcn_mfma_f32_32x32x16_bf16(kf, qr[d0], acc, 0, 0, 0);
                }
                p[kb2] = acc;
            }
            if (own && (kt + 63 > q0w)) {
#pragma unroll
                for (int kb2 = 0; kb2 < 2; ++kb2)
#pragma unroll
                    for (int r = 0; r < 16; ++r) { const int kpos = kt + 32 * kb2 + crow(r, hi); p[kb2][r] = (kpos <= qpos) ? p[kb2][r] : -1e30f; }
            }
            const bool ok = own || ((selmask >> ((si - n_own) >> 1)) & 1u);
            float mx = fmaxf(p[0][0], p[1][0]);
#pragma unroll
            for (int r = 1; r < 16; ++r) mx = fmaxf(mx, fmaxf(p[0][r], p[1][r]));
            mx = fmaxf(mx, __shfl_xor(mx, 32));
            mx = ok ? mx : -1e30f;
            if (__any(mx > m_run + ATT_THR)) {
                const float m_new = fmaxf(m_run, mx); const float alpha = __builtin_amdgcn_exp2f(m_run - m_new);
                m_run = m_new; l_run *= alpha;
#pragma unroll
                for (int dt = 0; dt < 4; ++dt)
#pragma unroll
                    for (int r = 0; r < 16; ++r) O[dt][r] *= alpha;
            }
            float ls = 0.f;
#pragma unroll
            for (int kb2 = 0; kb2 < 2; ++kb2)
#pragma unroll
                for (int r = 0; r < 16; ++r) { const float e = __builtin_amdgcn_exp2f(p[kb2][r] - m_run); p[kb2][r] = e; ls += e; }
            l_run += ok ? ls : 0.f;
            const unsigned okm = ok ? 0xffffffffu : 0u;
#pragma unroll
            for (int kb2 = 0; kb2 < 2; ++kb2)
#pragma unroll
                for (int s = 0; s < 2; ++s) {
                    v4u pw; pw.x = cvtpk(p[kb2][8 * s + 0], p[kb2][8 * s + 1]) & okm; pw.y = cvtpk(p[kb2][8 * s + 2], p[kb2][8 * s + 3]) & okm;
                    pw.z = cvtpk(p[kb2][8 * s + 4], p[kb2][8 * s + 5]) & okm; pw.w = cvtpk(p[kb2][8 * s + 6], p[kb2][8 * s + 7]) & okm;
                    const bf16x8 pf = __builtin_bit_cast(bf16x8, pw);
                    const int key0 = 32 * kb2 + 16 * s + 4 * hi + trq;
#pragma unroll
                    for (int dt = 0; dt < 4; ++dt) {
                        const int dby = (32 * dt + 16 * trg + 4 * trp) * 2;
                        const s16x4 lo = vtr(vb_ + key0 * 256 + (dby ^ ((key0 & 3) << 6)));
                        const s16x4 hi4 = vtr(vb_ + (key0 + 8) * 256 + (dby ^ (((key0 + 8) & 3) << 6)));
                        const bf16x8 vf = (bf16x8){lo[0], lo[1], lo[2], lo[3], hi4[0], hi4[1], hi4[2], hi4[3]};
                        O[dt] = __builtin_amdgcn_mfma_f32_32x32x16_bf16(vf, pf, O[dt], 0, 0, 0);
                    }
                }
        }
        VM_WAIT();
        __syncthreads();
    }
    LAS float* cb = (LAS float*)lds + (size_t)qg * 64 * 67;
    if (kvh == 1) {
        LAS float* cp = cb + lane * 67;
        cp[64] = m_run; cp[65] = l_run;
#pragma unroll
        for (int dt = 0; dt < 4; ++dt)
#pragma unroll
            for (int r = 0; r < 16; ++r) cp[dt * 16 + r] = O[dt][r];
    }
    __syncthreads();
    if (kvh == 0) {
        const LAS float* cp = cb + lane * 67;
        const float m1 = cp[64], l1 = cp[65];
        const float m = fmaxf(m_run, m1); const float a0 = __builtin_amdgcn_exp2f(m_run - m), a1 = __builtin_amdgcn_exp2f(m1 - m);
        float l = l_run * a0 + l1 * a1; l += __shfl_xor(l, 32);
        const float inv = 1.0f / l;
#pragma unroll
        for (int dt = 0; dt < 4; ++dt)
#pragma unroll
            for (int r = 0; r < 16; ++r) O[dt][r] = (O[dt][r] * a0 + cp[dt * 16 + r] * a1) * inv;
    }
    __syncthreads();
    if (kvh == 0) {
        LAS unsigned char* st = lds + 69632 + qg * (32 * 272);
#pragma unroll
        for (int dt = 0; dt < 4; ++dt)
#pragma unroll
            for (int rq = 0; rq < 4; ++rq) { v2u wv; wv.x = cvtpk(O[dt][4 * rq], O[dt][4 * rq + 1]); wv.y = cvtpk(O[dt][4 * rq + 2], O[dt][4 * rq + 3]);
                *(LAS v2u*)(st + r32 * 272 + (32 * dt + 8 * rq + 4 * hi) * 2) = wv; }
        LDS_WAIT(); asm volatile("" ::: "memory");
#pragma unroll
        for (int i = 0; i < 8; ++i) { const int row = i * 4 + (lane >> 4), ch = lane & 15;
            const v4u v = *(const LAS v4u*)(st + row * 272 + ch * 16);
            *(GAS v4u*)(YC + (tb + q0w + row) * D + C + h * AD + ch * 8) = v; }
    }
#undef STEP_KB
#undef ATT_LOAD
}
__device__ __forceinline__ void ph_wkv_r1(Frame& F, int L) { for (int u = F.vcu; u < NUNIT; u += F.G) wkv_r1_unit(F, L, u); }
__device__ __forceinline__ void ph_wkv_r2(Frame& F) { if (F.wave == 0) for (int id = F.vcu; id < BATCH * NH * 4; id += F.G) wkv_r2_wave(F, id >> 2, id & 3); }
__device__ __forceinline__ void ph_mixer(Frame& F, int L) {
    for (int u = F.vcu * NWAVES + F.wave; u < NUNIT; u += F.G * NWAVES) wkv_r3_wave(F, L, u);
    for (int it = F.vcu; it < BATCH * AH * NBLK; it += F.G) { const int bh = it >> 4, rem = it & 15, qlo = rem >> 1, hf = rem & 1;
        for (int k = 0; k < 2; ++k) attn2_unit(F, bh / AH, bh % AH, k ? qlo : NBLK - 1 - qlo, k ? hf : 1 - hf); }
}

constexpr int PH_PER_LAYER = 11, NPHASE = DEPTH * PH_PER_LAYER;
#ifndef MK_N_LAUNCHES
#define MK_N_LAUNCHES 1
#endif
struct Args { const float* in[24]; float* out; unsigned char* ws; int ph_lo, ph_hi, li, pad; };
__global__ void __launch_bounds__(NTHR, 2) mega_fwd(Args args) {
    extern __shared__ __attribute__((aligned(16))) unsigned char lds[];
    Frame F;
    F.lds = (LAS unsigned char*)lds;
    F.MISC = (volatile LAS unsigned*)(F.lds + MISC_OFF);
    F.tid = threadIdx.x; F.lane = F.tid & 63; F.wave = __builtin_amdgcn_readfirstlane(F.tid >> 6);
    F.G = gridDim.x; { const int bx = blockIdx.x; F.vcu = (F.G % 8 == 0) ? (bx % 8) * (F.G / 8) + bx / 8 : bx; }
    F.ws = args.ws; F.out = args.out; F.ctl = (gu32*)(args.ws + WS_CTL);
    for (int u = F.tid; u < (LDS_BYTES - LDSCTL_OFF) / 4; u += NTHR) ((LAS unsigned*)(F.lds + LDSCTL_OFF))[u] = 0u;
    __syncthreads();
    if (F.tid < 24) *(LAS unsigned long long*)(F.lds + PTAB_OFF + 8 * F.tid) = (unsigned long long)args.in[F.tid];
    __syncthreads();
    XcdBarrier bar; bar.bar = (unsigned*)(F.ctl + CW_BAR) + args.li * XCD_BAR_WORDS; bar.x = 0; bar.st = nullptr;
    const bool one_launch = (args.ph_hi - args.ph_lo) > 1;
    if (one_launch) bar = xcd_barrier_post((unsigned*)(F.ctl + CW_BAR) + args.li * XCD_BAR_WORDS, F.MISC + 8);
    bf16* HN = (bf16*)(F.ws + WS_HN); bf16* YC = (bf16*)(F.ws + WS_YC); bf16* Zb = (bf16*)(F.ws + WS_Z); bf16* U = (bf16*)(F.ws + WS_U);
    float* Y2 = (float*)(F.ws + WS_Y2); float* Mo = (float*)(F.ws + WS_M);
#ifdef PROBE_DUP_MASK
    bool dup_done = false;
#endif
    for (int ph = args.ph_lo; ph < args.ph_hi; ++ph) {
        const int L = ph / PH_PER_LAYER, p = ph % PH_PER_LAYER;
        { int t_ = threadIdx.x; asm volatile("" : "+v"(t_)); F.tid = t_; F.lane = t_ & 63; F.wave = __builtin_amdgcn_readfirstlane(t_ >> 6); }
        { unsigned long long w_ = (unsigned long long)args.ws, o_ = (unsigned long long)args.out; asm volatile("" : "+s"(w_), "+s"(o_)); F.ws = (unsigned char*)w_; F.out = (float*)o_; F.ctl = (gu32*)w_; }
        { int g_ = gridDim.x, b_ = blockIdx.x; asm volatile("" : "+s"(g_), "+s"(b_)); F.G = g_; F.bx = b_; F.vcu = (g_ % 8 == 0) ? (b_ % 8) * (g_ / 8) + b_ / 8 : b_; }
        { unsigned l_ = (unsigned)(unsigned long long)(LAS unsigned char*)lds; asm volatile("" : "+s"(l_)); F.lds = (LAS unsigned char*)(unsigned long long)l_; }
        switch (p) {
        case 0: ph_convert(F, L); break;
        case 1: { pg8::Gemm g{HN, (const bf16*)(F.ws + WS_WIN), T, (L == 0) ? NIN : NZ, D}; pg8::StaticOrder S; S.init(T, (L == 0) ? NIN : NZ, F.G, F.bx);
                  pg8::EpiBf16<0> E{Zb, NZ}; pg8::gemm_phase<pg8::EpiBf16<0>, pg8::StaticOrder, true, true>(F.lds, g, S, E, F.tid); } break;
        case 2: ph_prep(F, L); break;
        case 3: ph_wkv_r1(F, L); break;
        case 4: ph_wkv_r2(F); break;
        case 5: ph_mixer(F, L); break;
        case 6: { pg8::Gemm g{YC, (const bf16*)(F.ws + WS_WOUT), T, D, D}; pg8::StaticOrder S; S.init(T, D, F.G, F.bx);
                  pg8::EpiF32 E{Y2, D}; pg8::gemm_phase<pg8::EpiF32, pg8::StaticOrder, true, true>(F.lds, g, S, E, F.tid); } break;
        case 7: ph_resnorm(F, Y2, (L == 0) ? INP(I_X) : F.out, INP(I_NMIXPOST) + (size_t)L * D, INP(I_NMLPPRE) + (size_t)L * D, F.out, HN); break;
        case 8: { pg8::Gemm g{HN, (const bf16*)(F.ws + WS_WUP), T, FF, D}; pg8::StaticOrder S; S.init(T, FF, F.G, F.bx);
                  pg8::EpiBf16<2> E{U, FF}; pg8::gemm_phase<pg8::EpiBf16<2>, pg8::StaticOrder, true, true>(F.lds, g, S, E, F.tid); } break;
        case 9: { pg8::Gemm g{U, (const bf16*)(F.ws + WS_WDN), T, D, FF}; pg8::StaticOrder S; S.init(T, D, F.G, F.bx);
                  pg8::EpiF32 E{Mo, D}; pg8::gemm_phase<pg8::EpiF32, pg8::StaticOrder, true, true>(F.lds, g, S, E, F.tid); } break;
        case 10: ph_resnorm(F, Mo, F.out, INP(I_NMLPPOST) + (size_t)L * D, (L + 1 < DEPTH) ? INP(I_NMIXPRE) + (size_t)(L + 1) * D : nullptr, F.out, HN); break;
        }
        if (ph + 1 < args.ph_hi) xcd_barrier(bar);
#ifdef PROBE_DUP_MASK
        if (((PROBE_DUP_MASK >> p) & 1) && !dup_done) { dup_done = true; --ph; } else dup_done = false;
#endif
    }
}

extern "C" void kernel_launch(void* const* d_in, const int* in_sizes, int n_in, void* d_out, int out_size, void* d_ws, size_t ws_size, hipStream_t stream) {
    static int grid = 0;
    if (grid == 0) {
        if (n_in != 24 || in_sizes[0] != T * D || out_size != T * D || ws_size < WS_END) { fprintf(stderr, "kernel_launch: unexpected shapes (n_in %d, in0 %d, out %d, ws %zu)\n", n_in, n_in > 0 ? in_sizes[0] : -1, out_size, ws_size); grid = -1; return; }
        int dev = 0, cus = 0, per_cu = 0;
        if (hipGetDevice(&dev) != hipSuccess || hipDeviceGetAttribute(&cus, hipDeviceAttributeMultiprocessorCount, dev) != hipSuccess) { grid = -1; return; }
        if (hipFuncSetAttribute((const void*)mega_fwd, hipFuncAttributeMaxDynamicSharedMemorySize, LDS_BYTES) != hipSuccess) { fprintf(stderr, "kernel_launch: hipFuncSetAttribute failed\n"); grid = -1; return; }
        if (hipOccupancyMaxActiveBlocksPerMultiprocessor(&per_cu, (const void*)mega_fwd, NTHR, LDS_BYTES) != hipSuccess || per_cu < 1) { fprintf(stderr, "kernel_launch: occupancy query says %d\n", per_cu); per_cu = 1; }
        (void)hipGetLastError();
        grid = cus * (per_cu > 1 ? 1 : per_cu);
    }
    if (grid < 0) return;
    (void)hipMemsetAsync((char*)d_ws + WS_CTL, 0, CTL_ZERO_BYTES, stream);
    Args a{};
    for (int i = 0; i < 24; ++i) a.in[i] = (const float*)d_in[i];
    a.out = (float*)d_out; a.ws = (unsigned char*)d_ws;
    const int nl = MK_N_LAUNCHES;
    for (int li = 0; li < nl; ++li) {
        a.li = li; a.ph_lo = (int)((long)NPHASE * li / nl); a.ph_hi = (int)((long)NPHASE * (li + 1) / nl);
        if (a.ph_hi - a.ph_lo > 1) {
            void* kargs[] = {&a};
            hipError_t e = hipLaunchCooperativeKernel((const void*)mega_fwd, dim3(grid), dim3(NTHR), kargs, LDS_BYTES, stream);
            if (e != hipSuccess) fprintf(stderr, "kernel_launch: cooperative launch failed: %s (grid %d)\n", hipGetErrorString(e), grid);
        } else {
            hipLaunchKernelGGL(mega_fwd, dim3(grid), dim3(NTHR), LDS_BYTES, stream, a);
        }
    }
}
```

Before: 2.892 ms.

## Pipeline WKV chunk-state scan through LDS, stage gate tiles, tune barriers and layouts

The wkv_r2 state scan becomes one workgroup per head. Four producer waves stream chunk M/G tiles into a 5-slot LDS ring with global_load_lds, while four consumer waves run the serial MFMA recurrence; before, a single wave per block did both loading and compute. M, Ry and S are now stored in MFMA-fragment order so loads coalesce. The gate LoRA output is staged in LDS and written together with the v outputs, Z and VF reads are batched up front, wave_sum uses readlane in place of shuffles, and __syncthreads is replaced by a lightweight LDS barrier. The cost is a larger LDS footprint and more barriers in the serial scan.

```diff
diff --git a/kernel.hip b/kernel.hip
--- a/kernel.hip
+++ b/kernel.hip
@@ -196,6 +196,7 @@
 #define RLX_AGENT __ATOMIC_RELAXED, __HIP_MEMORY_SCOPE_AGENT
 #define LDS_WAIT() asm volatile("s_waitcnt lgkmcnt(0)" ::: "memory")
 #define VM_WAIT() asm volatile("s_waitcnt vmcnt(0)" ::: "memory")
+#define LDS_BARRIER() do { asm volatile("s_waitcnt lgkmcnt(0)" ::: "memory"); __builtin_amdgcn_s_barrier(); asm volatile("" ::: "memory"); } while (0)
 
 constexpr int NWAVES = 8, NTHR = 512;
 constexpr int BATCH = 2, SEQ = 4096, T = BATCH * SEQ, D = 2048, C = 1024, NH = 16, HD = 64;
@@ -226,7 +227,7 @@
 constexpr size_t WS_END = 502 * MiB;
 constexpr int CW_BAR = 4096;
 
-constexpr int RING_BYTES = 147456;
+constexpr int RING_BYTES = 155648;
 constexpr int LDSCTL_OFF = RING_BYTES, MISC_OFF = LDSCTL_OFF + 320;
 constexpr int LDS_BYTES = RING_BYTES + 1024;
 constexpr int PTAB_OFF = MISC_OFF + 128;
@@ -311,7 +312,7 @@
 __device__ __forceinline__ const float* inp_(const Frame& F, int i) {
     const unsigned long long v = *(const LAS unsigned long long*)(F.lds + PTAB_OFF + 8 * i);
     const unsigned lo = __builtin_amdgcn_readfirstlane((unsigned)v), hi = __builtin_amdgcn_readfirstlane((unsigned)(v >> 32));
-    return (const float*)(((unsigned long long)hi << 32) | lo);
+    return (const float*)(const GAS float*)(((unsigned long long)hi << 32) | lo);
 }
 #define INP(i) inp_(F, (i))
 #define DPP_ADD(v, ctrl) ((v) + __builtin_bit_cast(float, __builtin_amdgcn_update_dpp(0, __builtin_bit_cast(int, (v)), (ctrl), 0xF, 0xF, true)))
@@ -320,8 +321,9 @@
     v = DPP_ADD(v, 0x4E);
     v = DPP_ADD(v, 0x141);
     v = DPP_ADD(v, 0x140);
-    v += __shfl_xor(v, 16); v += __shfl_xor(v, 32);
-    return v;
+    const float r0 = __builtin_bit_cast(float, __builtin_amdgcn_readlane(__builtin_bit_cast(int, v), 0)), r1 = __builtin_bit_cast(float, __builtin_amdgcn_readlane(__builtin_bit_cast(int, v), 16));
+    const float r2 = __builtin_bit_cast(float, __builtin_amdgcn_readlane(__builtin_bit_cast(int, v), 32)), r3 = __builtin_bit_cast(float, __builtin_amdgcn_readlane(__builtin_bit_cast(int, v), 48));
+    return (r0 + r1) + (r2 + r3);
 }
 __device__ __forceinline__ void transpose_item(const float* W, int K, int N, bf16* WT, int row_off, LAS float* scr, int item, int lane) {
     const int nblk = N / 32, kb = item / nblk, nb = item % nblk, k0 = 64 * kb, n0 = 32 * nb;
@@ -446,7 +448,7 @@
     const int tid = F.tid, d = 8 * (tid & 7), tg = tid >> 3;
     const int tb = b * SEQ + blk * MB;
     LAS float* red = (LAS float*)F.lds;
-    __syncthreads();
+    LDS_BARRIER();
     float ks[16];
 #pragma unroll
     for (int q = 0; q < 16; ++q) ks[q] = 0.f;
@@ -473,7 +475,7 @@
     }
     *(LAS f32x4*)(red + tg * 128 + d) = (f32x4){ks[0], ks[1], ks[2], ks[3]}; *(LAS f32x4*)(red + tg * 128 + d + 4) = (f32x4){ks[4], ks[5], ks[6], ks[7]};
     *(LAS f32x4*)(red + tg * 128 + 64 + d) = (f32x4){ks[8], ks[9], ks[10], ks[11]}; *(LAS f32x4*)(red + tg * 128 + 64 + d + 4) = (f32x4){ks[12], ks[13], ks[14], ks[15]};
-    __syncthreads();
+    LDS_BARRIER();
     if (tid < 128) { float s = 0.f;
 #pragma unroll 8
         for (int w = 0; w < 64; ++w) s += red[w * 128 + tid];
@@ -491,7 +493,7 @@
 constexpr int L_ARA = 0, L_ARR = MATB, L_BKB = 2 * MATB, L_BKK = 3 * MATB, L_AT = 4 * MATB, L_BT = 5 * MATB, L_KT = 6 * MATB, L_VT = 7 * MATB;
 constexpr int L_AAB = 8 * MATB, L_AAK = 9 * MATB, L_ARB = 10 * MATB, L_ARK = 11 * MATB, L_ND = 12 * MATB, L_TB = L_ND + 4096;
 constexpr int XLP = 592;
-constexpr int L_XL = 8 * MATB, L_LW = L_XL + 64 * XLP, L_LA = L_LW + 16384, L_LV = L_LA + 8192, L_SEG = L_LV + 8192, L_GL = L_SEG + 2048;
+constexpr int L_XL = 8 * MATB, L_LW = L_XL + 64 * XLP, L_LA = L_LW + 16384, L_LV = L_LA + 8192, L_LG = L_LV + 8192, L_SEG = L_LG + 8192, L_GL = L_SEG + 2048;
 static_assert(L_TB + 2048 <= L_SEG && L_GL + 256 <= RING_BYTES, "wkv LDS map");
 constexpr int L_W2T = L_ARA, L_PT = L_BKB, L_QT = L_BKK;
 constexpr size_t WS_CM = WS_CHUNK, WS_CG = WS_CM + (size_t)NUNIT * 8192, WS_CRY = WS_CG + (size_t)NUNIT * 16384, WS_CYC = WS_CRY + (size_t)NUNIT * 8192;
@@ -510,15 +512,14 @@
     LAS unsigned char* lds = F.lds;
     const bf16* Z = (const bf16*)(F.ws + WS_Z);
     const size_t tok0 = (size_t)b * SEQ + (size_t)c * 64;
-    __syncthreads();
+    LDS_BARRIER();
     { const bf16* XLg = (const bf16*)(F.ws + WS_XL) + tok0 * 288;
       for (int idx = tid; idx < 64 * 36; idx += NTHR) { const int row = idx / 36, ch = idx - row * 36;
           *(LAS v4u*)(lds + L_XL + row * XLP + ch * 16) = *(const GAS v4u*)(XLg + row * 288 + ch * 8); } }
-    __syncthreads();
+    LDS_BARRIER();
     {
         const int nt = w & 3, mt0 = 2 * (w >> 2), cl = 16 * nt + fr, ch = h * HD + cl;
         const bf16* W2T = (const bf16*)(F.ws + WS_LW); const bf16* A2T = W2T + C * 64; const bf16* G2T = A2T + C * 64; const bf16* V2T = G2T + C * 128;
-        bf16* SG = (bf16*)(F.ws + WS_SG);
         const float w0c = INP(I_W0)[(size_t)L * C + ch], a0c = INP(I_A0)[(size_t)L * C + ch];
         const LAS unsigned char* xa0 = lds + L_XL + (16 * mt0 + fr) * XLP + g * 16; const LAS unsigned char* xa1 = xa0 + 16 * XLP;
         {
@@ -545,7 +546,7 @@
             for (int ks = 0; ks < 4; ++ks) { const bf16x8 bb = *(const GAS bf16x8*)(G2T + (size_t)ch * 128 + 32 * ks + 8 * g);
                 c0 = mfma32(*(const LAS bf16x8*)(xa0 + 256 + 64 * ks), bb, c0); c1 = mfma32(*(const LAS bf16x8*)(xa1 + 256 + 64 * ks), bb, c1); }
 #pragma unroll
-            for (int i = 0; i < 4; ++i) { SG[(tok0 + 16 * mt0 + 4 * g + i) * C + ch] = (bf16)f2bf(c0[i]); SG[(tok0 + 16 * mt0 + 16 + 4 * g + i) * C + ch] = (bf16)f2bf(c1[i]); }
+            for (int i = 0; i < 4; ++i) { ((LAS unsigned short*)(lds + L_LG))[(16 * mt0 + 4 * g + i) * 64 + cl] = (unsigned short)f2bf(c0[i]); ((LAS unsigned short*)(lds + L_LG))[(16 * mt0 + 16 + 4 * g + i) * 64 + cl] = (unsigned short)f2bf(c1[i]); }
         }
         if (L > 0) {
             const float v0c = INP(I_V0)[(size_t)(L - 1) * C + ch];
@@ -557,43 +558,55 @@
                 ((LAS unsigned short*)(lds + L_LV))[(16 * mt0 + 16 + 4 * g + i) * 64 + cl] = (unsigned short)f2bf(sigmoidf_(c1[i] + v0c)); }
         }
     }
-    __syncthreads();
+    LDS_BARRIER();
     {
         const int sg = w, j = lane, ch = h * HD + j;
         const float* mu = INP(I_MU) + (size_t)L * NSHIFT;
         const float mur = mu[ch], muk = mu[C + ch], muv = mu[2 * C + ch];
         const float kkc = INP(I_KK)[(size_t)L * C + ch], kac = INP(I_KA)[(size_t)L * C + ch], rkj = INP(I_RK)[(size_t)L * C + ch];
-        float* VF = (float*)(F.ws + WS_VF); bf16* SVg = (bf16*)(F.ws + WS_SV);
+        float* VF = (float*)(F.ws + WS_VF); bf16* SVg = (bf16*)(F.ws + WS_SV); bf16* SGg = (bf16*)(F.ws + WS_SG);
         const size_t tokA = tok0 + 8 * sg;
-        float zpr = 0.f, zpk = 0.f, zpv = 0.f;
-        if (c != 0 || sg != 0) { const bf16* zp = Z + (tokA - 1) * NZ; zpr = bf2f(zp[ch]); zpk = bf2f(zp[C + ch]); zpv = bf2f(zp[2 * C + ch]); }
-        float lw[8], cum[8], rf[8], kf[8], kkf[8], af[8]; unsigned vb[8];
+        const GAS bf16* Zg = (const GAS bf16*)Z + tokA * NZ + ch;
+        unsigned short zr_[9], zk_[9], zv_[9];
+        { const bool hasprev = (c != 0 || sg != 0); const GAS bf16* zp = hasprev ? (Zg - NZ) : Zg;
+          zr_[0] = zp[0]; zk_[0] = zp[C]; zv_[0] = zp[2 * C]; if (!hasprev) { zr_[0] = 0; zk_[0] = 0; zv_[0] = 0; } }
+#pragma unroll
+        for (int e = 0; e < 8; ++e) { zr_[e + 1] = Zg[(size_t)e * NZ]; zk_[e + 1] = Zg[(size_t)e * NZ + C]; zv_[e + 1] = Zg[(size_t)e * NZ + 2 * C]; }
+        float lw[8], cum[8], rf[8], kf[8], kkf[8], af[8], vfin[8]; unsigned vb[8];
+        float vfv[8];
+#pragma unroll
+        for (int e = 0; e < 8; ++e) vfv[e] = 0.f;
+        if (L > 0) { const GAS float* VFg = (const GAS float*)VF + tokA * C + ch;
+#pragma unroll
+            for (int e = 0; e < 8; ++e) vfv[e] = VFg[(size_t)e * C]; }
+        GAS bf16* SVo = (GAS bf16*)SVg + tokA * C + ch; GAS bf16* SGo = (GAS bf16*)SGg + tokA * C + ch;
 #pragma unroll
         for (int e = 0; e < 8; ++e) {
-            const bf16* zc = Z + (tokA + e) * NZ; const int t = 8 * sg + e;
-            const float zr = bf2f(zc[ch]), zk = bf2f(zc[C + ch]), zv = bf2f(zc[2 * C + ch]);
+            const int t = 8 * sg + e;
+            const float zr = bf2f(zr_[e + 1]), zk = bf2f(zk_[e + 1]), zv = bf2f(zv_[e + 1]), zpr = bf2f(zr_[e]), zpk = bf2f(zk_[e]), zpv = bf2f(zv_[e]);
             const float r = zr + (zpr - zr) * mur, k = zk + (zpk - zk) * muk; float v = zv + (zpv - zv) * muv;
-            zpr = zr; zpk = zk; zpv = zv;
             lw[e] = ((const LAS float*)(lds + L_LW))[t * 64 + j];
             const float a = bf2f(((const LAS unsigned short*)(lds + L_LA))[t * 64 + j]);
-            const size_t o = (tokA + e) * C + ch;
-            if (L == 0) VF[o] = v; else { const float sv = bf2f(((const LAS unsigned short*)(lds + L_LV))[t * 64 + j]); v = v + (VF[o] - v) * sv; }
-            vb[e] = f2bf(v); SVg[o] = (bf16)vb[e];
+            { const float sv = bf2f(((const LAS unsigned short*)(lds + L_LV))[t * 64 + j]); const float v1 = v + (vfv[e] - v) * sv; v = (L > 0) ? v1 : v; }
+            vfin[e] = v; vb[e] = f2bf(v); SVo[(size_t)e * C] = (bf16)vb[e]; SGo[(size_t)e * C] = ((const LAS unsigned short*)(lds + L_LG))[t * 64 + j];
             float kk = k * kkc; const float ss = wave_sum(kk * kk); kk = kk / fmaxf(sqrtf(ss), 1e-12f);
             rf[e] = r; kf[e] = k * (1.f + (a - 1.f) * kac); kkf[e] = kk; af[e] = a;
         }
+        if (L == 0) { GAS float* VFo = (GAS float*)VF + tokA * C + ch;
+#pragma unroll
+            for (int e = 0; e < 8; ++e) VFo[(size_t)e * C] = vfin[e]; }
         float run = 0.f;
 #pragma unroll
         for (int e = 0; e < 8; ++e) { run += lw[e]; cum[e] = run; }
         LAS float* seg = (LAS float*)(lds + L_SEG);
         seg[sg * 64 + j] = run;
-        __syncthreads();
+        LDS_BARRIER();
         float off = 0.f, tot = 0.f;
 #pragma unroll
         for (int s2 = 0; s2 < 8; ++s2) { const float v = seg[s2 * 64 + j]; tot += v; off += (s2 < sg) ? v : 0.f; }
         if (sg == 0) ((LAS float*)(lds + L_GL))[j] = __expf(tot);
         unsigned at8[4], bt8[4], kt8[4], vt8[4];
-        float* BON = (float*)(F.ws + WS_BON);
+        GAS float* BON = (GAS float*)(F.ws + WS_BON);
 #pragma unroll
         for (int e = 0; e < 8; ++e) {
             const float cu = cum[e] + off, ce = cu - lw[e];
@@ -614,7 +627,7 @@
         *(LAS v4u*)(lds + L_KT + j * CP + sg * 16) = (v4u){kt8[0], kt8[1], kt8[2], kt8[3]};
         *(LAS v4u*)(lds + L_VT + j * CP + sg * 16) = (v4u){vt8[0], vt8[1], vt8[2], vt8[3]};
     }
-    __syncthreads();
+    LDS_BARRIER();
     {
         const int tq = w & 3; const bool isA = w < 4;
         const LAS unsigned char* Bsrc = lds + (isA ? L_ARA : L_ARR) + (16 * tq + fr) * CP + g * 16;
@@ -637,7 +650,7 @@
             if (isA && isB && sq == tq) *(LAS f32x4*)(lds + L_ND + tq * 1024 + fr * 64 + g * 16) = acc;
         }
     }
-    __syncthreads();
+    LDS_BARRIER();
     if (w == 0) {
         const int bi = lane >> 4, cc = lane & 15;
         const LAS float* Nb = (const LAS float*)(lds + L_ND + bi * 1024);
@@ -663,7 +676,7 @@
             *(LAS v2u*)(lds + L_W2T + (16 * nt + fr) * CP + (16 * mt + 4 * g) * 2) = pk4(acc);
         }
     }
-    __syncthreads();
+    LDS_BARRIER();
     {
         const LAS unsigned char* rhs = lds + (w < 4 ? L_AT : L_W2T) + (16 * (w & 3) + fr) * CP;
         LAS unsigned char* xout = lds + (w < 4 ? L_PT : L_QT) + (16 * (w & 3) + fr) * CP;
@@ -685,7 +698,7 @@
             *(LAS v2u*)(xout + (16 * bq + 4 * g) * 2) = xb;
         }
     }
-    __syncthreads();
+    LDS_BARRIER();
     {
         const int nt = w & 3;
         const LAS float* GL = (const LAS float*)(lds + L_GL);
@@ -706,7 +719,7 @@
                 acc = mfma32(*(const LAS bf16x8*)Ap, bb0, acc); acc = mfma32(*(const LAS bf16x8*)(Ap + 64), bb1, acc);
 #pragma unroll
                 for (int i = 0; i < 4; ++i) acc[i] = glj * (acc[i] + ((16 * mt + 4 * g + i == jn) ? 1.f : 0.f));
-                *(GAS v2u*)(Mg + jn * 64 + 16 * mt + 4 * g) = pk4(acc);
+                *(GAS v2u*)(Mg + (((nt * 2 + (mt >> 1)) * 2 + (mt & 1)) * 64 + lane) * 4) = pk4(acc);
                 const LAS unsigned char* Ab = lds + L_BT + (16 * mt + fr) * CP + g * 16;
                 const LAS unsigned char* Ak = lds + L_KT + (16 * mt + fr) * CP + g * 16;
                 f32x4 ga = (f32x4){0.f, 0.f, 0.f, 0.f};
@@ -730,7 +743,7 @@
                 const v2u rv = *(const LAS v2u*)(lds + L_ARR + tn * CP + (16 * mt + 4 * g) * 2);
                 f32x4 acc = (f32x4){bflo(rv.x), bfhi(rv.x), bflo(rv.y), bfhi(rv.y)};
                 acc = mfma32(*(const LAS bf16x8*)Ap, bb0, acc); acc = mfma32(*(const LAS bf16x8*)(Ap + 64), bb1, acc);
-                *(GAS v2u*)(Ryg + tn * 64 + 16 * mt + 4 * g) = pk4(acc);
+                *(GAS v2u*)(Ryg + ((nt * 4 + mt) * 64 + lane) * 4) = pk4(acc);
                 const LAS unsigned char* Aq = lds + L_QT + (16 * mt + fr) * CP + g * 16;
                 const LAS unsigned char* Av = lds + L_VT + (16 * mt + fr) * CP + g * 16;
                 f32x4 ya = (f32x4){0.f, 0.f, 0.f, 0.f};
@@ -741,37 +754,46 @@
         }
     }
 }
-__device__ __forceinline__ void wkv_r2_wave(Frame& F, int bh, int nt) {
-    const int lane = F.lane, fr = lane & 15, g = lane >> 4;
+constexpr int R2_SLOT = 8192 + 16384, R2_NS = 5;
+__device__ __forceinline__ void wkv_r2_head(Frame& F, int bh) {
+    const int lane = F.lane, w = F.wave, nt = w & 3;
+    LAS unsigned char* lds = F.lds;
     const bf16* Mg = (const bf16*)(F.ws + WS_CM) + (size_t)bh * NCHK * 4096;
     const float* Gg = (const float*)(F.ws + WS_CG) + (size_t)bh * NCHK * 4096;
     bf16* Sg = (bf16*)(F.ws + WS_CS) + (size_t)bh * NCHK * 4096;
     f32x4 S[4];
 #pragma unroll
     for (int mt = 0; mt < 4; ++mt) S[mt] = (f32x4){0.f, 0.f, 0.f, 0.f};
-    v2u mA[4][2][2]; f32x4 gC[4];
-#define R2_LOAD(cidx) do { const bf16* Mc_ = Mg + (size_t)(cidx) * 4096; const float* Gc_ = Gg + (size_t)(cidx) * 4096; \
-        _Pragma("unroll") for (int mt = 0; mt < 4; ++mt) { gC[mt] = *(const GAS f32x4*)(Gc_ + ((nt * 4 + mt) * 64 + lane) * 4); \
-            _Pragma("unroll") for (int ks = 0; ks < 2; ++ks) { const bf16* mp = Mc_ + (16 * mt + fr) * 64 + 32 * ks + 4 * g; mA[mt][ks][0] = *(const GAS v2u*)mp; mA[mt][ks][1] = *(const GAS v2u*)(mp + 16); } } } while (0)
-    R2_LOAD(0);
+#define R2_ISSUE(cidx) do { const int sl_ = (cidx) % R2_NS; const bf16* Mc_ = Mg + (size_t)(cidx) * 4096; const float* Gc_ = Gg + (size_t)(cidx) * 4096; \
+        _Pragma("unroll") for (int i_ = 0; i_ < 2; ++i_) { const int pi_ = nt * 2 + i_; __builtin_amdgcn_global_load_lds((const GAS unsigned*)(Mc_ + pi_ * 512 + lane * 8), (LAS unsigned*)(lds + sl_ * R2_SLOT + pi_ * 1024), 16, 0, 0); } \
+        _Pragma("unroll") for (int i_ = 0; i_ < 4; ++i_) { const int pi_ = nt * 4 + i_; __builtin_amdgcn_global_load_lds((const GAS unsigned*)(Gc_ + pi_ * 256 + lane * 4), (LAS unsigned*)(lds + sl_ * R2_SLOT + 8192 + pi_ * 1024), 16, 0, 0); } } while (0)
+    LDS_BARRIER();
+    if (w >= 4) { R2_ISSUE(0); R2_ISSUE(1); R2_ISSUE(2); R2_ISSUE(3); asm volatile("s_waitcnt vmcnt(18)" ::: "memory"); }
+    LDS_BARRIER();
     for (int c = 0; c < NCHK; ++c) {
-        v2u sb[4];
-#pragma unroll
-        for (int mt = 0; mt < 4; ++mt) { sb[mt] = pk4(S[mt]); *(GAS v2u*)(Sg + (size_t)c * 4096 + (16 * nt + fr) * 64 + 16 * mt + 4 * g) = sb[mt]; }
-        const bf16x8 bf0 = __builtin_bit_cast(bf16x8, (v4u){sb[0].x, sb[0].y, sb[1].x, sb[1].y});
-        const bf16x8 bf1 = __builtin_bit_cast(bf16x8, (v4u){sb[2].x, sb[2].y, sb[3].x, sb[3].y});
-        f32x4 Sn[4];
-#pragma unroll
-        for (int mt = 0; mt < 4; ++mt) {
-            const bf16x8 a0 = __builtin_bit_cast(bf16x8, (v4u){mA[mt][0][0].x, mA[mt][0][0].y, mA[mt][0][1].x, mA[mt][0][1].y});
-            const bf16x8 a1 = __builtin_bit_cast(bf16x8, (v4u){mA[mt][1][0].x, mA[mt][1][0].y, mA[mt][1][1].x, mA[mt][1][1].y});
-            Sn[mt] = mfma32(a0, bf0, gC[mt]); Sn[mt] = mfma32(a1, bf1, Sn[mt]);
-        }
-        if (c + 1 < NCHK) R2_LOAD(c + 1);
-#pragma unroll
-        for (int mt = 0; mt < 4; ++mt) S[mt] = Sn[mt];
-    }
-#undef R2_LOAD
+        if (w >= 4) {
+            if (c + 4 < NCHK) { R2_ISSUE(c + 4); asm volatile("s_waitcnt vmcnt(18)" ::: "memory"); }
+            else asm volatile("s_waitcnt vmcnt(0)" ::: "memory");
+        } else {
+            const LAS unsigned char* sp_ = lds + (c % R2_NS) * R2_SLOT;
+            v2u sb[4];
+#pragma unroll
+            for (int mt = 0; mt < 4; ++mt) { sb[mt] = pk4(S[mt]); *(GAS v2u*)(Sg + (size_t)c * 4096 + ((nt * 4 + mt) * 64 + lane) * 4) = sb[mt]; }
+            const bf16x8 bf0 = __builtin_bit_cast(bf16x8, (v4u){sb[0].x, sb[0].y, sb[1].x, sb[1].y});
+            const bf16x8 bf1 = __builtin_bit_cast(bf16x8, (v4u){sb[2].x, sb[2].y, sb[3].x, sb[3].y});
+#pragma unroll
+            for (int mt = 0; mt < 4; ++mt) {
+                const LAS unsigned char* mp = sp_ + ((mt * 4) * 64 + lane) * 8;
+                const v2u a00 = *(const LAS v2u*)mp, a01 = *(const LAS v2u*)(mp + 512), a10 = *(const LAS v2u*)(mp + 1024), a11 = *(const LAS v2u*)(mp + 1536);
+                f32x4 acc = *(const LAS f32x4*)(sp_ + 8192 + ((nt * 4 + mt) * 64 + lane) * 16);
+                acc = mfma32(__builtin_bit_cast(bf16x8, (v4u){a00.x, a00.y, a01.x, a01.y}), bf0, acc);
+                acc = mfma32(__builtin_bit_cast(bf16x8, (v4u){a10.x, a10.y, a11.x, a11.y}), bf1, acc);
+                S[mt] = acc;
+            }
+        }
+        LDS_BARRIER();
+    }
+#undef R2_ISSUE
 }
 __device__ __forceinline__ void wkv_r3_wave(Frame& F, int L, int unit) {
     const int c = unit % NCHK, bh = unit / NCHK, h = bh % NH, b = bh / NH;
@@ -787,14 +809,16 @@
 #pragma unroll
     for (int mt = 0; mt < 4; ++mt)
 #pragma unroll
-        for (int ks = 0; ks < 2; ++ks) sa[mt][ks] = *(const GAS bf16x8*)(Sg + (16 * mt + fr) * 64 + 32 * ks + 8 * g);
+        for (int ks = 0; ks < 2; ++ks) { const v2u s0 = *(const GAS v2u*)(Sg + ((mt * 4 + 2 * ks) * 64 + lane) * 4), s1 = *(const GAS v2u*)(Sg + ((mt * 4 + 2 * ks + 1) * 64 + lane) * 4);
+            sa[mt][ks] = __builtin_bit_cast(bf16x8, (v4u){s0.x, s0.y, s1.x, s1.y}); }
     f32x4 lgv[4], lbv[4];
 #pragma unroll
     for (int mt = 0; mt < 4; ++mt) { lgv[mt] = *(const GAS f32x4*)(lg + 16 * mt + 4 * g); lbv[mt] = *(const GAS f32x4*)(lb + 16 * mt + 4 * g); }
 #pragma unroll
     for (int nt = 0; nt < 4; ++nt) {
         const int t = 16 * nt + fr;
-        const bf16x8 rb0 = *(const GAS bf16x8*)(Ryg + t * 64 + 8 * g), rb1 = *(const GAS bf16x8*)(Ryg + t * 64 + 32 + 8 * g);
+        const v2u r00 = *(const GAS v2u*)(Ryg + ((nt * 4 + 0) * 64 + lane) * 4), r01 = *(const GAS v2u*)(Ryg + ((nt * 4 + 1) * 64 + lane) * 4), r10 = *(const GAS v2u*)(Ryg + ((nt * 4 + 2) * 64 + lane) * 4), r11 = *(const GAS v2u*)(Ryg + ((nt * 4 + 3) * 64 + lane) * 4);
+        const bf16x8 rb0 = __builtin_bit_cast(bf16x8, (v4u){r00.x, r00.y, r01.x, r01.y}), rb1 = __builtin_bit_cast(bf16x8, (v4u){r10.x, r10.y, r11.x, r11.y});
         f32x4 y[4]; float s = 0.f;
 #pragma unroll
         for (int mt = 0; mt < 4; ++mt) {
@@ -836,7 +860,7 @@
     const int tid = F.tid, lane = F.lane, w = F.wave, qg = w & 3, kvh = w >> 2, r32 = lane & 31, hi = lane >> 5;
     LAS unsigned char* lds = F.lds;
     const size_t tb = (size_t)b * SEQ; const int q0w = qb * MB + 128 * half + 32 * qg;
-    __syncthreads();
+    LDS_BARRIER();
     for (int i = tid; i < NBLK * AD; i += NTHR) { const float v = KM[(size_t)(b * AH + h) * NBLK * AD + i]; const unsigned hb = f2bf(v); const float rem = v - __builtin_bit_cast(float, hb << 16);
         ((LAS unsigned short*)(lds + A_KM))[i] = (unsigned short)hb; ((LAS unsigned short*)(lds + A_KM + 4096))[i] = (unsigned short)f2bf(rem); }
     bf16x8 qr[8];
@@ -851,7 +875,7 @@
         __builtin_amdgcn_global_load_lds((const GAS unsigned*)(Kg + (size_t)(kb_ + row_) * C + ((dl_cs ^ (row_ & 15)) << 3)), (LAS unsigned*)(lds + A_KB + (bi) * 32768 + pi_ * 1024), 16, 0, 0); \
         __builtin_amdgcn_global_load_lds((const GAS unsigned*)(Vg + (size_t)(kb_ + row_) * NZ + ((dl_cs ^ ((row_ & 3) << 2)) << 3)), (LAS unsigned*)(lds + A_VB + (bi) * 32768 + pi_ * 1024), 16, 0, 0); } } while (0)
     ATT_LOAD(0, 0);
-    __syncthreads();
+    LDS_BARRIER();
     unsigned selmask;
     {
         f32x16 ga = (f32x16){0.f};
@@ -881,7 +905,7 @@
     for (int dt = 0; dt < 4; ++dt) O[dt] = (f32x16){0.f};
     float m_run = -1e30f, l_run = 0.f;
     VM_WAIT();
-    __syncthreads();
+    LDS_BARRIER();
     const int qpos = q0w + r32;
     const int trq = (lane & 15) >> 2, trp = lane & 3, trg = (lane >> 4) & 1;
     for (int si = 0; si < NS; ++si) {
@@ -950,7 +974,7 @@
                 }
         }
         VM_WAIT();
-        __syncthreads();
+        LDS_BARRIER();
     }
     LAS float* cb = (LAS float*)lds + (size_t)qg * 64 * 67;
     if (kvh == 1) {
@@ -961,7 +985,7 @@
 #pragma unroll
             for (int r = 0; r < 16; ++r) cp[dt * 16 + r] = O[dt][r];
     }
-    __syncthreads();
+    LDS_BARRIER();
     if (kvh == 0) {
         const LAS float* cp = cb + lane * 67;
         const float m1 = cp[64], l1 = cp[65];
@@ -973,7 +997,7 @@
 #pragma unroll
             for (int r = 0; r < 16; ++r) O[dt][r] = (O[dt][r] * a0 + cp[dt * 16 + r] * a1) * inv;
     }
-    __syncthreads();
+    LDS_BARRIER();
     if (kvh == 0) {
         LAS unsigned char* st = lds + 69632 + qg * (32 * 272);
 #pragma unroll
@@ -990,8 +1014,8 @@
 #undef STEP_KB
 #undef ATT_LOAD
 }
-__device__ __forceinline__ void ph_wkv_r1(Frame& F, int L) { for (int u = F.vcu; u < NUNIT; u += F.G) wkv_r1_unit(F, L, u); }
-__device__ __forceinline__ void ph_wkv_r2(Frame& F) { if (F.wave == 0) for (int id = F.vcu; id < BATCH * NH * 4; id += F.G) wkv_r2_wave(F, id >> 2, id & 3); }
+__device__ __forceinline__ void ph_wkv_r1(Frame& F, int L) { const int upc = (NUNIT + F.G - 1) / F.G; for (int k = 0; k < upc; ++k) { const int u = F.vcu * upc + k; if (u < NUNIT) wkv_r1_unit(F, L, u); } }
+__device__ __forceinline__ void ph_wkv_r2(Frame& F) { for (int bh = F.vcu; bh < BATCH * NH; bh += F.G) wkv_r2_head(F, bh); }
 __device__ __forceinline__ void ph_mixer(Frame& F, int L) {
     for (int u = F.vcu * NWAVES + F.wave; u < NUNIT; u += F.G * NWAVES) wkv_r3_wave(F, L, u);
     for (int it = F.vcu; it < BATCH * AH * NBLK; it += F.G) { const int bh = it >> 4, rem = it & 15, qlo = rem >> 1, hf = rem & 1;
@@ -1026,7 +1050,7 @@
     for (int ph = args.ph_lo; ph < args.ph_hi; ++ph) {
         const int L = ph / PH_PER_LAYER, p = ph % PH_PER_LAYER;
         { int t_ = threadIdx.x; asm volatile("" : "+v"(t_)); F.tid = t_; F.lane = t_ & 63; F.wave = __builtin_amdgcn_readfirstlane(t_ >> 6); }
-        { unsigned long long w_ = (unsigned long long)args.ws, o_ = (unsigned long long)args.out; asm volatile("" : "+s"(w_), "+s"(o_)); F.ws = (unsigned char*)w_; F.out = (float*)o_; F.ctl = (gu32*)w_; }
+        { unsigned long long w_ = (unsigned long long)args.ws, o_ = (unsigned long long)args.out; asm volatile("" : "+s"(w_), "+s"(o_)); F.ws = (unsigned char*)(GAS unsigned char*)w_; F.out = (float*)(GAS float*)o_; F.ctl = (gu32*)w_; }
         { int g_ = gridDim.x, b_ = blockIdx.x; asm volatile("" : "+s"(g_), "+s"(b_)); F.G = g_; F.bx = b_; F.vcu = (g_ % 8 == 0) ? (b_ % 8) * (g_ / 8) + b_ / 8 : b_; }
         { unsigned l_ = (unsigned)(unsigned long long)(LAS unsigned char*)lds; asm volatile("" : "+s"(l_)); F.lds = (LAS unsigned char*)(unsigned long long)l_; }
         switch (p) {
```

Measured after the change: 2.431 ms. 15.9% less time.
